# Optimization experiments

Hardware: AMD Instinct MI355X
Metric: run time of the kernel (lower is better)

Reference implementation:

```python
"""One inference step of a 4-layer hybrid decoder trunk for two request groups that share all weights.

Layer i uses token mixer (i mod 2): even layers use native sparse attention (NSA: compressed-block,
selected-block top-k with gathered blocks, sliding-window), odd layers use the Griffin RG-LRU recurrent block.
Every layer is then followed by a causal ConvFFN (gated GeLU MLP with a width-3 causal depthwise convolution
between the up-projection and the activation). Normalisation is DeepNorm post-LayerNorm
x <- LN(alpha*x + f(x)). After the channel mixer a Gemma-3n style per-layer input embedding is added:
x <- x + sigmoid(x W_gate) * (p[i] W_proj). No positional encoding is added to attention scores (NoPE).

Inputs
  x_prompt (BATCH, SEQ, D_MODEL)             positions 0..SEQ-1
  x_sample (DEC_BATCH, DEC_SEQ, D_MODEL)     positions PAST_LEN..PAST_LEN+DEC_SEQ-1
  cache_nsa_kv (N_ATTN_LAYERS, n_pool_pages, PAGE_SIZE, 4, KV_GROUPS, HEAD_DIM)
      paged past rows [k_cmp, v_cmp, k_sel, v_sel]
  cache_nsa_win (N_ATTN_LAYERS, DEC_BATCH, min(WINDOW, PAST_LEN), 2, KV_GROUPS, HEAD_DIM)  [k_win, v_win]
  state_rglru_h (N_REC_LAYERS, DEC_BATCH, D_RNN)
  state_rglru_conv (N_REC_LAYERS, DEC_BATCH, RG_CONV - 1, D_RNN)
  state_ffn_conv (DEPTH, DEC_BATCH, FFN_CONV - 1, 2 * D_FF)
  page_table (DEC_BATCH, PAST_LEN // PAGE_SIZE) int32
  p_prompt (DEPTH, BATCH, SEQ, D_PLE), p_sample (DEPTH, DEC_BATCH, DEC_SEQ, D_PLE)
  weights (see setup_inputs)

Returns the tuple
  (y_prompt (BATCH, SEQ, D_MODEL),
   y_sample (DEC_BATCH, DEC_SEQ, D_MODEL),
   kv_rows_prompt (N_ATTN_LAYERS, BATCH, SEQ, 4, KV_GROUPS, HEAD_DIM),
   kv_rows_sample (N_ATTN_LAYERS, DEC_BATCH, DEC_SEQ, 4, KV_GROUPS, HEAD_DIM),
   win_prompt (N_ATTN_LAYERS, BATCH, min(WINDOW, SEQ), 2, KV_GROUPS, HEAD_DIM),
   win_sample (N_ATTN_LAYERS, DEC_BATCH, min(WINDOW, PAST_LEN), 2, KV_GROUPS, HEAD_DIM),
   rglru_h_prompt (N_REC_LAYERS, BATCH, D_RNN), rglru_h_sample (N_REC_LAYERS, DEC_BATCH, D_RNN),
   rglru_conv_prompt (N_REC_LAYERS, BATCH, RG_CONV - 1, D_RNN),
   rglru_conv_sample (N_REC_LAYERS, DEC_BATCH, RG_CONV - 1, D_RNN),
   ffn_conv_prompt (DEPTH, BATCH, FFN_CONV - 1, 2 * D_FF),
   ffn_conv_sample (DEPTH, DEC_BATCH, FFN_CONV - 1, 2 * D_FF))
"""
import jax, jax.numpy as jnp
from jax import lax

D_MODEL = 1024
BATCH = 8
SEQ = 2048
DEPTH = 4
DEC_BATCH = 128
DEC_SEQ = 4
PAST_LEN = 2048
PAGE_SIZE = 128

N_MIXERS = 2
N_ATTN_LAYERS = (DEPTH + 1) // 2
N_REC_LAYERS = DEPTH // 2
N_HEADS = 16
HEAD_DIM = D_MODEL // N_HEADS
KV_GROUPS = 2
HEADS_PER_GROUP = N_HEADS // KV_GROUPS
CMP_BLOCK = 32
CMP_STRIDE = 16
CMP_HIDDEN = 256
SEL_BLOCK = 64
SEL_TOPK = 16
WINDOW = 512
Q_BLOCK = 64
NSA_Q_COLS = N_HEADS * HEAD_DIM
NSA_KV_COLS = 6 * KV_GROUPS * HEAD_DIM
NSA_IN_COLS = NSA_Q_COLS + NSA_KV_COLS + 3 * N_HEADS
ATTN_SCALE = HEAD_DIM ** -0.5
FORCE_SCORE = 1e6
NEG_INF = -1e30
D_RNN = D_MODEL
RG_BLOCKS = 4
RG_BLOCK_DIM = D_RNN // RG_BLOCKS
RG_CONV = 4
RG_C = 8.0
D_FF = 3 * D_MODEL
FFN_CONV = 3
D_PLE = 256
ALPHA = (2 * DEPTH) ** 0.25
BETA = (8 * DEPTH) ** -0.25
LN_EPS = 1e-5


def layer_norm(x, g, b):
    xf = x.astype(jnp.float32)
    mu = jnp.mean(xf, axis=-1, keepdims=True)
    var = jnp.mean(jnp.square(xf - mu), axis=-1, keepdims=True)
    y = (xf - mu) * lax.rsqrt(var + LN_EPS) * g.astype(jnp.float32) + b.astype(jnp.float32)
    return y.astype(x.dtype)


def masked_softmax(s, mask):
    s = jnp.where(mask, s, NEG_INF)
    m = jnp.max(s, axis=-1, keepdims=True)
    e = jnp.where(mask, jnp.exp(s - m), 0.0)
    return e / jnp.maximum(jnp.sum(e, axis=-1, keepdims=True), 1e-30)


def causal_dwconv(u, w, b, prev):
    K = w.shape[0]
    T = u.shape[1]
    ext = jnp.concatenate([prev.astype(u.dtype), u], axis=1)
    out = b + ext[:, 0:T] * w[0]
    for k in range(1, K):
        out = out + ext[:, k:k + T] * w[k]
    return out, ext[:, T:]


def nsa_project(x, w_in):
    B, T, _ = x.shape
    proj = x @ w_in
    q = proj[..., :NSA_Q_COLS].reshape(B, T, KV_GROUPS, HEADS_PER_GROUP, HEAD_DIM)
    kv = proj[..., NSA_Q_COLS:NSA_Q_COLS + NSA_KV_COLS].reshape(B, T, 6, KV_GROUPS, HEAD_DIM)
    gates = jax.nn.sigmoid(proj[..., NSA_Q_COLS + NSA_KV_COLS:]).reshape(B, T, KV_GROUPS, HEADS_PER_GROUP, 3)
    return q, kv, gates


def compress(rows, pe, w1, b1, w2):
    nc = (rows.shape[1] - CMP_BLOCK) // CMP_STRIDE + 1
    idx = jnp.arange(nc)[:, None] * CMP_STRIDE + jnp.arange(CMP_BLOCK)[None, :]
    blk = rows[:, idx] + pe[:, None, :]
    hid = jax.nn.gelu(jnp.einsum('bclgd,ldh->bcgh', blk, w1) + b1)
    return jnp.einsum('bcgh,hd->bcgd', hid, w2)


def nsa_keys(rows, cmp):
    pe, w1, b1, w2 = cmp
    B, Tk = rows.shape[:2]
    kc = compress(rows[:, :, 0], pe[0], w1[0], b1[0], w2[0])
    vc = compress(rows[:, :, 1], pe[1], w1[1], b1[1], w2[1])
    nc = kc.shape[1]
    c_start = jnp.arange(nc) * CMP_STRIDE
    c_end = c_start + (CMP_BLOCK - 1)
    ns = -(-Tk // SEL_BLOCK)
    b_start = jnp.arange(ns) * SEL_BLOCK
    overlap = ((c_start[:, None] < b_start[None, :] + SEL_BLOCK)
               & (c_end[:, None] >= b_start[None, :])).astype(jnp.float32)
    sel = jnp.pad(rows[:, :, 2:4], ((0, 0), (0, ns * SEL_BLOCK - Tk), (0, 0), (0, 0), (0, 0)))
    sel = sel.reshape(B, ns, SEL_BLOCK, 2, KV_GROUPS, HEAD_DIM).transpose(3, 0, 4, 1, 2, 5)
    return (kc, vc, c_end, sel[0], sel[1], overlap)


def nsa_attend(q, gates, q_pos, ctx, kw, vw, w_pos):
    kc, vc, c_end, ks, vs, overlap = ctx
    B, Q = q.shape[:2]
    ns = ks.shape[2]
    f32 = jnp.float32
    s_c = jnp.einsum('bqghd,bcgd->bghqc', q, kc).astype(f32) * ATTN_SCALE
    p_c = masked_softmax(s_c, c_end[None, :] <= q_pos[:, None])
    o_c = jnp.einsum('bghqc,bcgd->bqghd', p_c.astype(vc.dtype), vc)
    imp = jnp.einsum('bghqc,cn->bgqn', p_c, overlap)
    blk = jnp.arange(ns)[None, :]
    cur = (q_pos // SEL_BLOCK)[:, None]
    imp = jnp.where((blk == 0) | (blk == cur) | (blk == cur - 1), FORCE_SCORE, imp)
    imp = jnp.where(blk > cur, -1.0, imp)
    n_top = min(SEL_TOPK, ns)
    _, idx = lax.top_k(imp, n_top)
    bi = jnp.arange(B)[:, None, None, None]
    gi = jnp.arange(KV_GROUPS)[None, :, None, None]
    k_sel = ks[bi, gi, idx].reshape(B, KV_GROUPS, Q, n_top * SEL_BLOCK, HEAD_DIM)
    v_sel = vs[bi, gi, idx].reshape(B, KV_GROUPS, Q, n_top * SEL_BLOCK, HEAD_DIM)
    s_pos = (idx[..., None] * SEL_BLOCK + jnp.arange(SEL_BLOCK)).reshape(B, KV_GROUPS, Q, n_top * SEL_BLOCK)
    s_s = jnp.einsum('bqghd,bgqkd->bghqk', q, k_sel).astype(f32) * ATTN_SCALE
    p_s = masked_softmax(s_s, (s_pos <= q_pos[None, None, :, None])[:, :, None])
    o_s = jnp.einsum('bghqk,bgqkd->bqghd', p_s.astype(v_sel.dtype), v_sel)
    s_w = jnp.einsum('bqghd,bwgd->bghqw', q, kw).astype(f32) * ATTN_SCALE
    dist = q_pos[:, None] - w_pos[None, :]
    p_w = masked_softmax(s_w, (dist >= 0) & (dist <= WINDOW) & (w_pos[None, :] >= 0))
    o_w = jnp.einsum('bghqw,bwgd->bqghd', p_w.astype(vw.dtype), vw)
    g = gates.astype(o_c.dtype)
    return g[..., 0:1] * o_c + g[..., 1:2] * o_s + g[..., 2:3] * o_w


def nsa_prompt(x, w_in, w_out, cmp):
    B, T, _ = x.shape
    q, kv, gates = nsa_project(x, w_in)
    ctx = nsa_keys(kv[:, :, :4], cmp)
    kw_pad = jnp.pad(kv[:, :, 4:6], ((0, 0), (WINDOW, 0), (0, 0), (0, 0), (0, 0)))
    nb = T // Q_BLOCK
    qb = q.reshape(B, nb, Q_BLOCK, KV_GROUPS, HEADS_PER_GROUP, HEAD_DIM).swapaxes(0, 1)
    gb = gates.reshape(B, nb, Q_BLOCK, KV_GROUPS, HEADS_PER_GROUP, 3).swapaxes(0, 1)

    def block(args):
        qc, gc, c = args
        start = c * Q_BLOCK
        kwc = lax.dynamic_slice_in_dim(kw_pad, start, WINDOW + Q_BLOCK, axis=1)
        q_pos = start + jnp.arange(Q_BLOCK)
        w_pos = start - WINDOW + jnp.arange(WINDOW + Q_BLOCK)
        return nsa_attend(qc, gc, q_pos, ctx, kwc[:, :, 0], kwc[:, :, 1], w_pos)

    o = lax.map(block, (qb, gb, jnp.arange(nb)))
    o = o.swapaxes(0, 1).reshape(B, T, N_HEADS * HEAD_DIM)
    return o @ w_out, kv[:, :, :4], kv[:, T - min(WINDOW, T):, 4:6]


def nsa_sample(x, kv_pool, page_table, win_buf, w_in, w_out, cmp):
    B, S, _ = x.shape
    q, kv, gates = nsa_project(x, w_in)
    past = kv_pool[page_table]
    past = past.reshape(B, -1, 4, KV_GROUPS, HEAD_DIM)
    P = past.shape[1]
    rows = jnp.concatenate([past.astype(kv.dtype), kv[:, :, :4]], axis=1)
    ctx = nsa_keys(rows, cmp)
    Wb = win_buf.shape[1]
    kw = jnp.concatenate([win_buf.astype(kv.dtype), kv[:, :, 4:6]], axis=1)
    q_pos = P + jnp.arange(S)
    w_pos = P - Wb + jnp.arange(Wb + S)
    o = nsa_attend(q, gates, q_pos, ctx, kw[:, :, 0], kw[:, :, 1], w_pos)
    return o.reshape(B, S, N_HEADS * HEAD_DIM) @ w_out, kv[:, :, :4], kw[:, S:]


def rglru_scan(x, h0, ga_w, ga_b, gx_w, gx_b, lam):
    B, T, _ = x.shape
    f32 = jnp.float32
    xb = x.reshape(B, T, RG_BLOCKS, RG_BLOCK_DIM)
    r = jax.nn.sigmoid((jnp.einsum('btnc,ncd->btnd', xb, ga_w).reshape(B, T, D_RNN) + ga_b).astype(f32))
    i = jax.nn.sigmoid((jnp.einsum('btnc,ncd->btnd', xb, gx_w).reshape(B, T, D_RNN) + gx_b).astype(f32))
    log_a = -RG_C * r * jax.nn.softplus(-lam.astype(f32))
    a = jnp.exp(log_a)
    u = jnp.sqrt(-jnp.expm1(2.0 * log_a)) * i * x.astype(f32)

    def step(h, au):
        a_t, u_t = au
        h = a_t * h + u_t
        return h, h

    h_last, hs = lax.scan(step, h0.astype(f32), (a.swapaxes(0, 1), u.swapaxes(0, 1)))
    return hs.swapaxes(0, 1).astype(x.dtype), h_last.astype(h0.dtype)


def rglru_block(x, h0, conv_prev, w_in, conv_w, conv_b, ga_w, ga_b, gx_w, gx_b, lam, w_out):
    u = x @ w_in
    gate_br, rec_br = u[..., :D_RNN], u[..., D_RNN:]
    rec, conv_state = causal_dwconv(rec_br, conv_w, conv_b, conv_prev)
    h, h_last = rglru_scan(rec, h0, ga_w, ga_b, gx_w, gx_b, lam)
    return (h * jax.nn.gelu(gate_br)) @ w_out, h_last, conv_state


def conv_ffn(x, prev, w_up, conv_w, conv_b, w_down):
    u, state = causal_dwconv(x @ w_up, conv_w, conv_b, prev)
    return (jax.nn.gelu(u[..., :D_FF]) * u[..., D_FF:]) @ w_down, state


def layer_tail(x, mix, ffn_prev, p, ln_mg, ln_mb, ln_fg, ln_fb, w_up, conv_w, conv_b, w_down, w_proj, w_gate):
    h = layer_norm(ALPHA * x + mix, ln_mg, ln_mb)
    f, ffn_state = conv_ffn(h, ffn_prev, w_up, conv_w, conv_b, w_down)
    h = layer_norm(ALPHA * h + f, ln_fg, ln_fb)
    return h + jax.nn.sigmoid(h @ w_gate) * (p @ w_proj), ffn_state


def setup_inputs(seed: int = 0) -> dict:
    key = jax.random.key(seed)
    keys = iter(jax.random.split(key, 64))

    def nrm(shape, scale):
        return jax.random.normal(next(keys), shape, jnp.float32) * scale

    n_pages = PAST_LEN // PAGE_SIZE
    n_pool = (DEC_BATCH * n_pages * 5) // 4
    win_buf = min(WINDOW, PAST_LEN)
    A, R = N_ATTN_LAYERS, N_REC_LAYERS
    x_prompt = nrm((BATCH, SEQ, D_MODEL), 1.0)
    x_sample = nrm((DEC_BATCH, DEC_SEQ, D_MODEL), 1.0)
    cache_nsa_kv = nrm((A, n_pool, PAGE_SIZE, 4, KV_GROUPS, HEAD_DIM), 1.0)
    cache_nsa_win = nrm((A, DEC_BATCH, win_buf, 2, KV_GROUPS, HEAD_DIM), 1.0)
    state_rglru_h = nrm((R, DEC_BATCH, D_RNN), 0.5)
    state_rglru_conv = nrm((R, DEC_BATCH, RG_CONV - 1, D_RNN), 1.0)
    state_ffn_conv = nrm((DEPTH, DEC_BATCH, FFN_CONV - 1, 2 * D_FF), 1.0)
    page_table = jax.random.permutation(next(keys), n_pool)[:DEC_BATCH * n_pages]
    page_table = page_table.reshape(DEC_BATCH, n_pages).astype(jnp.int32)
    p_prompt = nrm((DEPTH, BATCH, SEQ, D_PLE), 1.0)
    p_sample = nrm((DEPTH, DEC_BATCH, DEC_SEQ, D_PLE), 1.0)
    u = jax.random.uniform(next(keys), (R, D_RNN), jnp.float32, 0.9, 0.999)
    s = u ** (1.0 / RG_C)
    rg_lambda = jnp.log(s) - jnp.log1p(-s)
    return {
        'x_prompt': x_prompt,
        'x_sample': x_sample,
        'cache_nsa_kv': cache_nsa_kv,
        'cache_nsa_win': cache_nsa_win,
        'state_rglru_h': state_rglru_h,
        'state_rglru_conv': state_rglru_conv,
        'state_ffn_conv': state_ffn_conv,
        'page_table': page_table,
        'p_prompt': p_prompt,
        'p_sample': p_sample,
        'nsa_w_in': nrm((A, D_MODEL, NSA_IN_COLS), D_MODEL ** -0.5),
        'nsa_w_out': nrm((A, N_HEADS * HEAD_DIM, D_MODEL), BETA * (N_HEADS * HEAD_DIM) ** -0.5),
        'nsa_cmp_pe': nrm((A, 2, CMP_BLOCK, HEAD_DIM), 0.1),
        'nsa_cmp_w1': nrm((A, 2, CMP_BLOCK, HEAD_DIM, CMP_HIDDEN), (CMP_BLOCK * HEAD_DIM) ** -0.5),
        'nsa_cmp_b1': nrm((A, 2, CMP_HIDDEN), 0.01),
        'nsa_cmp_w2': nrm((A, 2, CMP_HIDDEN, HEAD_DIM), CMP_HIDDEN ** -0.5),
        'rg_w_in': nrm((R, D_MODEL, 2 * D_RNN), D_MODEL ** -0.5),
        'rg_conv_w': nrm((R, RG_CONV, D_RNN), RG_CONV ** -0.5),
        'rg_conv_b': nrm((R, D_RNN), 0.01),
        'rg_gate_a_w': nrm((R, RG_BLOCKS, RG_BLOCK_DIM, RG_BLOCK_DIM), RG_BLOCK_DIM ** -0.5),
        'rg_gate_a_b': nrm((R, D_RNN), 0.01),
        'rg_gate_x_w': nrm((R, RG_BLOCKS, RG_BLOCK_DIM, RG_BLOCK_DIM), RG_BLOCK_DIM ** -0.5),
        'rg_gate_x_b': nrm((R, D_RNN), 0.01),
        'rg_lambda': rg_lambda,
        'rg_w_out': nrm((R, D_RNN, D_MODEL), BETA * D_RNN ** -0.5),
        'ffn_w_up': nrm((DEPTH, D_MODEL, 2 * D_FF), D_MODEL ** -0.5),
        'ffn_conv_w': nrm((DEPTH, FFN_CONV, 2 * D_FF), FFN_CONV ** -0.5),
        'ffn_conv_b': nrm((DEPTH, 2 * D_FF), 0.01),
        'ffn_w_down': nrm((DEPTH, D_FF, D_MODEL), BETA * D_FF ** -0.5),
        'ln_mix_g': 1.0 + nrm((DEPTH, D_MODEL), 0.05),
        'ln_mix_b': nrm((DEPTH, D_MODEL), 0.02),
        'ln_ffn_g': 1.0 + nrm((DEPTH, D_MODEL), 0.05),
        'ln_ffn_b': nrm((DEPTH, D_MODEL), 0.02),
        'ple_w_proj': nrm((DEPTH, D_PLE, D_MODEL), 0.5 * D_PLE ** -0.5),
        'ple_w_gate': nrm((DEPTH, D_MODEL, D_MODEL), D_MODEL ** -0.5),
    }


def reference(x_prompt, x_sample, cache_nsa_kv, cache_nsa_win, state_rglru_h, state_rglru_conv,
              state_ffn_conv, page_table, p_prompt, p_sample,
              nsa_w_in, nsa_w_out, nsa_cmp_pe, nsa_cmp_w1, nsa_cmp_b1, nsa_cmp_w2,
              rg_w_in, rg_conv_w, rg_conv_b, rg_gate_a_w, rg_gate_a_b, rg_gate_x_w, rg_gate_x_b,
              rg_lambda, rg_w_out,
              ffn_w_up, ffn_conv_w, ffn_conv_b, ffn_w_down,
              ln_mix_g, ln_mix_b, ln_ffn_g, ln_ffn_b, ple_w_proj, ple_w_gate):
    xp, xs = x_prompt, x_sample
    bp = xp.shape[0]
    kv_p, kv_s, win_p, win_s = [], [], [], []
    h_p, h_s, rc_p, rc_s = [], [], [], []
    fc_p, fc_s = [], []
    for i in range(DEPTH):
        j = i // N_MIXERS
        if i % N_MIXERS == 0:
            cmp = (nsa_cmp_pe[j], nsa_cmp_w1[j], nsa_cmp_b1[j], nsa_cmp_w2[j])
            mix_p, rows_p, wnd_p = nsa_prompt(xp, nsa_w_in[j], nsa_w_out[j], cmp)
            mix_s, rows_s, wnd_s = nsa_sample(xs, cache_nsa_kv[j], page_table, cache_nsa_win[j],
                                              nsa_w_in[j], nsa_w_out[j], cmp)
            kv_p.append(rows_p)
            kv_s.append(rows_s)
            win_p.append(wnd_p)
            win_s.append(wnd_s)
        else:
            rg = (rg_w_in[j], rg_conv_w[j], rg_conv_b[j], rg_gate_a_w[j], rg_gate_a_b[j],
                  rg_gate_x_w[j], rg_gate_x_b[j], rg_lambda[j], rg_w_out[j])
            h0 = jnp.zeros((bp, D_RNN), jnp.float32)
            c0 = jnp.zeros((bp, RG_CONV - 1, D_RNN), xp.dtype)
            mix_p, hl_p, cs_p = rglru_block(xp, h0, c0, *rg)
            mix_s, hl_s, cs_s = rglru_block(xs, state_rglru_h[j], state_rglru_conv[j], *rg)
            h_p.append(hl_p)
            h_s.append(hl_s)
            rc_p.append(cs_p)
            rc_s.append(cs_s)
        tail = (ln_mix_g[i], ln_mix_b[i], ln_ffn_g[i], ln_ffn_b[i], ffn_w_up[i], ffn_conv_w[i],
                ffn_conv_b[i], ffn_w_down[i], ple_w_proj[i], ple_w_gate[i])
        f0 = jnp.zeros((bp, FFN_CONV - 1, 2 * D_FF), xp.dtype)
        xp, fs_p = layer_tail(xp, mix_p, f0, p_prompt[i], *tail)
        xs, fs_s = layer_tail(xs, mix_s, state_ffn_conv[i], p_sample[i], *tail)
        fc_p.append(fs_p)
        fc_s.append(fs_s)
    return (xp, xs,
            jnp.stack(kv_p), jnp.stack(kv_s),
            jnp.stack(win_p), jnp.stack(win_s),
            jnp.stack(h_p), jnp.stack(h_s),
            jnp.stack(rc_p), jnp.stack(rc_s),
            jnp.stack(fc_p), jnp.stack(fc_s))
```

## Files before the change

kernel.hip:

```cpp
#include <hip/hip_runtime.h>
#include <cstdio>
#include <cstdint>

#ifndef MK_ONE_LAUNCH
#define MK_ONE_LAUNCH 1
#endif
#ifndef PROBE_MASK
#define PROBE_MASK 0ull
#endif

#define LAS __attribute__((address_space(3)))
#define GAS __attribute__((address_space(1)))
typedef unsigned short bf16_t;
typedef short bf16x8 __attribute__((ext_vector_type(8)));
typedef short s16x4 __attribute__((ext_vector_type(4)));
typedef float f32x4 __attribute__((ext_vector_type(4)));
typedef float f32x2 __attribute__((ext_vector_type(2)));
typedef float f32x16 __attribute__((ext_vector_type(16)));
typedef unsigned u32x4 __attribute__((ext_vector_type(4)));
typedef unsigned u32x2 __attribute__((ext_vector_type(2)));

constexpr int D = 1024, BATCH = 8, SEQ = 2048, DEPTH = 4, DECB = 128, DECS = 4, PAST = 2048, PAGE = 128;
constexpr int MP = BATCH * SEQ, MS = DECB * DECS, MT = MP + MS;
constexpr int NPOOL = 2560, NPAGES = 16;
constexpr int DFF = 3072, DPLE = 256;
constexpr int NSA_N = 1840, NSA_NP = 2048;
constexpr float ALPHA = 1.6817928305074290f;
constexpr float LN_EPS = 1e-5f;
constexpr float QSCALE = 0.125f * 1.4426950408889634f;

constexpr size_t O_YP = 0;
constexpr size_t O_YS = O_YP + (size_t)MP * D;
constexpr size_t O_KVP = O_YS + (size_t)MS * D;
constexpr size_t O_KVS = O_KVP + (size_t)2 * MP * 512;
constexpr size_t O_WINP = O_KVS + (size_t)2 * MS * 512;
constexpr size_t O_WINS = O_WINP + (size_t)2 * BATCH * 512 * 256;
constexpr size_t O_HP = O_WINS + (size_t)2 * DECB * 512 * 256;
constexpr size_t O_HS = O_HP + (size_t)2 * BATCH * D;
constexpr size_t O_RCP = O_HS + (size_t)2 * DECB * D;
constexpr size_t O_RCS = O_RCP + (size_t)2 * BATCH * 3 * D;
constexpr size_t O_FCP = O_RCS + (size_t)2 * DECB * 3 * D;
constexpr size_t O_FCS = O_FCP + (size_t)4 * BATCH * 2 * 6144;
constexpr size_t O_END = O_FCS + (size_t)4 * DECB * 2 * 6144;
static_assert(O_END == 78053376, "output size");

constexpr size_t MiB = 1u << 20;
constexpr size_t WS_CTL = 0, CTL_ZERO_BYTES = 1 * MiB;
constexpr size_t WS_W_NSA_IN = 2 * MiB;
constexpr size_t WS_W_NSA_OUT = WS_W_NSA_IN + 8 * MiB;
constexpr size_t WS_W_CMP1 = WS_W_NSA_OUT + 4 * MiB;
constexpr size_t WS_W_CMP2 = WS_W_CMP1 + 4 * MiB;
constexpr size_t WS_W_RG_IN = WS_W_CMP2 + 1 * MiB;
constexpr size_t WS_W_RG_G = WS_W_RG_IN + 8 * MiB;
constexpr size_t WS_W_RG_OUT = WS_W_RG_G + 2 * MiB;
constexpr size_t WS_W_UP = WS_W_RG_OUT + 4 * MiB;
constexpr size_t WS_W_DOWN = WS_W_UP + 48 * MiB;
constexpr size_t WS_W_PROJ = WS_W_DOWN + 24 * MiB;
constexpr size_t WS_W_GATE = WS_W_PROJ + 2 * MiB;
constexpr size_t WS_B1PART = WS_W_GATE + 8 * MiB;
constexpr size_t WS_X32 = WS_B1PART + 1 * MiB;
constexpr size_t WS_XB = WS_X32 + 66 * MiB;
constexpr size_t WS_PB = WS_XB + 33 * MiB;
constexpr size_t WS_PP = WS_PB + 33 * MiB;
constexpr size_t WS_CS = WS_PP + 132 * MiB;
constexpr size_t WS_HIDS = WS_CS + 257 * MiB;
constexpr size_t WS_KCS = WS_HIDS + 64 * MiB;
constexpr size_t WS_QB = WS_KCS + 16 * MiB;
constexpr size_t WS_KV6 = WS_QB + 33 * MiB;
constexpr size_t WS_KVS = WS_KV6 + 25 * MiB;
constexpr size_t WS_G32 = WS_KVS + 1 * MiB;
constexpr size_t WS_HIDP = WS_G32 + 4 * MiB;
constexpr size_t WS_KCP = WS_HIDP + 2 * MiB;
constexpr size_t WS_OB = WS_KCP + 1 * MiB;
constexpr size_t WS_PRE = WS_OB + 33 * MiB;
constexpr size_t WS_H32 = WS_PRE + 66 * MiB;
constexpr size_t WS_HB = WS_H32 + 66 * MiB;
constexpr size_t WS_U = WS_HB + 33 * MiB;
constexpr size_t WS_ACT = WS_U + 198 * MiB;
constexpr size_t WS_GG = WS_ACT + 99 * MiB;
constexpr size_t WS_RECB = WS_GG + 33 * MiB;
constexpr size_t WS_REC = WS_RECB + 33 * MiB;
constexpr size_t WS_AA = WS_REC + 33 * MiB;
constexpr size_t WS_UU = WS_AA + 66 * MiB;
constexpr size_t WS_CA = WS_UU + 66 * MiB;
constexpr size_t WS_CH = WS_CA + 1 * MiB;
constexpr size_t WS_HG = WS_CH + 1 * MiB;
constexpr size_t WS_SPT = WS_HG + 33 * MiB;
constexpr size_t WS_END = WS_SPT + 1 * MiB;

constexpr int CW_BAR = 4096;

constexpr int RING_BYTES = 131072;
constexpr int LDSCTL_OFF = RING_BYTES, MISC_OFF = LDSCTL_OFF + 320;
constexpr int LDS_B1P_OFF = RING_BYTES + 1024;
constexpr int LDS_BYTES = 147456;
constexpr int NWAVES = 8;

__device__ __forceinline__ unsigned f2bf(float f) { unsigned u = __builtin_bit_cast(unsigned, f); return (u + 0x7fffu + ((u >> 16) & 1u)) >> 16; }
__device__ __forceinline__ unsigned pk2(float lo, float hi) { return f2bf(lo) | (f2bf(hi) << 16); }
__device__ __forceinline__ float bf2f(unsigned short h) { return __builtin_bit_cast(float, (unsigned)h << 16); }
__device__ __forceinline__ float bflo(unsigned w) { return __builtin_bit_cast(float, w << 16); }
__device__ __forceinline__ float bfhi(unsigned w) { return __builtin_bit_cast(float, w & 0xffff0000u); }
__device__ __forceinline__ float sigm(float x) { return 1.f / (1.f + __expf(-x)); }
__device__ __forceinline__ float gelu_t(float x) { const float u = 0.7978845608028654f * (x + 0.044715f * x * x * x); return x / (1.f + __expf(-2.f * u)); }
__device__ __forceinline__ float ex2(float x) { return __builtin_amdgcn_exp2f(x); }
__device__ __forceinline__ void unpack8(const u32x4& w, float (&f)[8]) { f[0] = bflo(w.x); f[1] = bfhi(w.x); f[2] = bflo(w.y); f[3] = bfhi(w.y); f[4] = bflo(w.z); f[5] = bfhi(w.z); f[6] = bflo(w.w); f[7] = bfhi(w.w); }
__device__ __forceinline__ int make_tid(int wave) { unsigned ones = ~0u; asm volatile("" : "+s"(ones)); asm volatile("" : "+s"(wave)); return wave * 64 + (int)__builtin_amdgcn_mbcnt_hi(ones, __builtin_amdgcn_mbcnt_lo(ones, 0u)); }
#define LDS_WAIT() asm volatile("s_waitcnt lgkmcnt(0)" ::: "memory")
#define VM_WAIT() asm volatile("s_waitcnt vmcnt(0)" ::: "memory")

namespace pg8 {
constexpr int BM = 256, BK = 64, HALF = 128, HTB = HALF * BK * 2, STAGE_BYTES = 8 * HTB, NXCD = 8, WGM = 8;
__host__ __device__ __forceinline__ int lds_byte(int r, int c) { const int st = (r >> 4) * 2 + (c >> 5), rr = r & 15, cc = c & 31, ob = rr * 64 + cc * 2; return st * 1024 + (ob ^ (((ob >> 9) & 1) << 5)); }
__host__ __device__ __forceinline__ void stage_rc(int b, int& R, int& C) { const int st = b / 1024, sb = b % 1024, swz = sb ^ (((sb >> 9) & 1) << 5); R = (st >> 1) * 16 + swz / 64; C = (st & 1) * 32 + (swz % 64) / 2; }
__host__ __device__ __forceinline__ int perm32(int rho) { const int n = rho >> 4, i = rho & 15; return 8 * (i >> 2) + 4 * n + (i & 3); }

struct Unit { int pm, pn; long aoff, boff; };
struct Gemm { const bf16_t* A; const bf16_t* Bt; int lda, ldb, K; };

struct Sched {
    int nM, nN, nwg, G, c;
    long a_tile, b_tile;
    int a_pn_mul; long a_pn_bytes;
    int b_pm_mul; long b_pm_bytes;
    __device__ void init(int nM_, int nN_, int G_, int c_, int lda, int ldb) {
        nM = nM_; nN = nN_; nwg = nM * nN; G = G_; c = c_; a_tile = (long)BM * lda * 2; b_tile = (long)BM * ldb * 2;
        a_pn_mul = 0; a_pn_bytes = 0; b_pm_mul = 0; b_pm_bytes = 0; }
    __device__ static constexpr int rmul(int div) { return (65536 + div - 1) / div; }
    __device__ bool next(int i, Unit& u) const {
        const long L = (long)i * G + c; if (L >= nwg) return false;
        int wgid = (int)L; { const int q = nwg / NXCD, r = nwg % NXCD, xcd = wgid % NXCD, off = wgid / NXCD; wgid = (xcd < r ? xcd * (q + 1) : r * (q + 1) + (xcd - r) * q) + off; }
        const int nig = WGM * nN, gid = wgid / nig, fm = gid * WGM, gsz = (nM - fm) < WGM ? (nM - fm) : WGM;
        u.pm = fm + ((wgid % nig) % gsz); u.pn = (wgid % nig) / gsz;
        u.aoff = (long)u.pm * a_tile + (long)((u.pn * a_pn_mul) >> 16) * a_pn_bytes; u.boff = (long)u.pn * b_tile + (long)((u.pm * b_pm_mul) >> 16) * b_pm_bytes;
        return true; }
};

template <class Epi>
__device__ __forceinline__ void gemm_phase(LAS unsigned char* lds, const Gemm g, const Sched& S, const Epi& E, int tid_in) {
    const int tid = tid_in, wid = __builtin_amdgcn_readfirstlane(tid >> 6), lane = tid & 63, wr = wid >> 2, wc = wid & 3, fr = lane & 15, fq = lane >> 4;
    int K_ = g.K; asm volatile("" : "+s"(K_));
    const int K = K_, nt = K / BK;
    unsigned voffA, voffB;
    { int R, C; stage_rc(tid * 16, R, C); const int Rb = (R & ~31) + perm32(R & 31); voffA = (unsigned)(R * g.lda + C) * 2u; voffB = (unsigned)(Rb * g.ldb + C) * 2u; }
    const size_t piecevoffA = (size_t)64 * g.lda * 2, piecevoffB = (size_t)64 * g.ldb * 2;
    const size_t kstep = (size_t)(BK * 2);
    const size_t hstepA = (size_t)HALF * g.lda * 2, hstepB = (size_t)HALF * g.ldb * 2;
    const unsigned ldsw = (unsigned)wid * 1024u;
    const int aoff = lds_byte(wr * 64 + fr, fq * 8), boff = lds_byte(wc * 32 + fr, fq * 8);
#define PG8_SA(b, h) (((b) * 2 + (h)) * HTB)
#define PG8_SB(b, h) ((4 + (b) * 2 + (h)) * HTB)
#define PG8_STAGE_(bufoff, gbase, voff, piece) do { \
        __builtin_amdgcn_global_load_lds((const unsigned*)((const char*)(gbase) + (voff)), (LAS unsigned*)(lds + (bufoff) + ldsw), 16, 0, 0); \
        __builtin_amdgcn_global_load_lds((const unsigned*)((const char*)(gbase) + (piece) + (voff)), (LAS unsigned*)(lds + (bufoff) + ldsw + 8192), 16, 0, 0); } while (0)
#define PG8_STAGE(bufoff, gbase, voff) PG8_STAGE_(bufoff, gbase, voff, piece##voff)
#define PG8_LDA(dst, b, h) do { _Pragma("unroll") for (int m = 0; m < 4; ++m) _Pragma("unroll") for (int k = 0; k < 2; ++k) dst[m][k] = *(const LAS bf16x8*)(lds + PG8_SA(b, h) + aoff + m * 2048 + k * 1024); } while (0)
#define PG8_LDB(dst, b, h) do { _Pragma("unroll") for (int n = 0; n < 2; ++n) _Pragma("unroll") for (int k = 0; k < 2; ++k) dst[n][k] = *(const LAS bf16x8*)(lds + PG8_SB(b, h) + boff + n * 2048 + k * 1024); } while (0)
#define PG8_MMA(ai, bj, At, Bt) do { __builtin_amdgcn_s_setprio(1); _Pragma("unroll") for (int m = 0; m < 4; ++m) _Pragma("unroll") for (int n = 0; n < 2; ++n) _Pragma("unroll") for (int k = 0; k < 2; ++k) \
        acc[ai][bj][m][n] = __builtin_amdgcn_mfma_f32_16x16x32_bf16(Bt[n][k], At[m][k], acc[ai][bj][m][n], 0, 0, 0); __builtin_amdgcn_s_setprio(0); } while (0)
#define PG8_WAIT_V(n) asm volatile("s_waitcnt vmcnt(" #n ")" ::: "memory")
#define PG8_WAIT_L(n) asm volatile("s_waitcnt lgkmcnt(" #n ")" ::: "memory")
#define PG8_BAR __builtin_amdgcn_s_barrier()
#define PG8_SCHED __builtin_amdgcn_sched_barrier(0)
    Unit cur, nxt; int ui = 0;
    if (!S.next(0, cur)) return;
    f32x4 acc[2][2][4][2];
#pragma unroll
    for (int a = 0; a < 2; ++a)
#pragma unroll
        for (int b = 0; b < 2; ++b)
#pragma unroll
            for (int m = 0; m < 4; ++m)
#pragma unroll
                for (int n = 0; n < 2; ++n) acc[a][b][m][n] = (f32x4){0.f, 0.f, 0.f, 0.f};
    bf16x8 At[4][2], B0[2][2], B1[2][2];
    const char* cA = (const char*)g.A + cur.aoff; const char* cB = (const char*)g.Bt + cur.boff;
    PG8_STAGE(PG8_SB(0, 0), cB, voffB); PG8_STAGE(PG8_SB(0, 1), cB + hstepB, voffB); PG8_STAGE(PG8_SA(0, 0), cA, voffA); PG8_STAGE(PG8_SA(0, 1), cA + hstepA, voffA);
    if (wr == 1) PG8_BAR;
    PG8_WAIT_V(2); PG8_BAR;
    PG8_STAGE(PG8_SB(1, 0), cB + kstep, voffB); PG8_STAGE(PG8_SA(1, 0), cA + kstep, voffA); PG8_STAGE(PG8_SB(1, 1), cB + hstepB + kstep, voffB);
    PG8_WAIT_V(6); PG8_BAR;
    for (;;) {
        const bool has_next = S.next(ui + 1, nxt);
        const char* nA = has_next ? (const char*)g.A + nxt.aoff : cA; const char* nB = has_next ? (const char*)g.Bt + nxt.boff : cB;
        for (int t = 0; t < nt; t += 2) {
            const bool last = (t == nt - 2);
            const char* a1 = cA + (size_t)(t + 1) * kstep;
            const char* a2 = last ? nA : cA + (size_t)(t + 2) * kstep; const char* b2 = last ? nB : cB + (size_t)(t + 2) * kstep;
            const char* a3 = a2 + kstep; const char* b3 = b2 + kstep;
            PG8_LDB(B0, 0, 0); PG8_LDB(B1, 0, 1); PG8_SCHED; PG8_LDA(At, 0, 0); PG8_STAGE(PG8_SA(1, 1), a1 + hstepA, voffA);
            PG8_WAIT_V(8); PG8_WAIT_L(0); PG8_BAR; PG8_MMA(0, 0, At, B0); PG8_MMA(0, 1, At, B1); PG8_BAR; PG8_SCHED;
            PG8_LDA(At, 0, 1); PG8_STAGE(PG8_SB(0, 0), b2, voffB); PG8_STAGE(PG8_SB(0, 1), b2 + hstepB, voffB); PG8_STAGE(PG8_SA(0, 0), a2, voffA);
            PG8_WAIT_V(8); PG8_WAIT_L(0); PG8_BAR; PG8_MMA(1, 0, At, B0); PG8_MMA(1, 1, At, B1); PG8_BAR; PG8_SCHED;
            PG8_LDB(B0, 1, 0); PG8_LDB(B1, 1, 1); PG8_SCHED; PG8_LDA(At, 1, 0); PG8_STAGE(PG8_SA(0, 1), a2 + hstepA, voffA);
            PG8_WAIT_V(8); PG8_WAIT_L(0); PG8_BAR; PG8_MMA(0, 0, At, B0); PG8_MMA(0, 1, At, B1); PG8_BAR; PG8_SCHED;
            PG8_LDA(At, 1, 1); PG8_STAGE(PG8_SB(1, 0), b3, voffB); PG8_STAGE(PG8_SB(1, 1), b3 + hstepB, voffB); PG8_STAGE(PG8_SA(1, 0), a3, voffA);
            PG8_WAIT_V(8); PG8_WAIT_L(0); PG8_BAR; PG8_MMA(1, 0, At, B0); PG8_MMA(1, 1, At, B1); PG8_BAR; PG8_SCHED;
        }
        if (wr == 0) PG8_BAR;
        E(acc, cur, wr, wc, fr, fq);
        if (!has_next) break;
#pragma unroll
        for (int a = 0; a < 2; ++a)
#pragma unroll
            for (int b = 0; b < 2; ++b)
#pragma unroll
                for (int m = 0; m < 4; ++m)
#pragma unroll
                    for (int n = 0; n < 2; ++n) acc[a][b][m][n] = (f32x4){0.f, 0.f, 0.f, 0.f};
        cur = nxt; cA = nA; cB = nB; ++ui;
        if (wr == 1) PG8_BAR;
    }
    PG8_WAIT_V(0);
    PG8_BAR;
#undef PG8_SA
#undef PG8_SB
#undef PG8_STAGE
#undef PG8_STAGE_
#undef PG8_LDA
#undef PG8_LDB
#undef PG8_MMA
#undef PG8_WAIT_V
#undef PG8_WAIT_L
#undef PG8_BAR
#undef PG8_SCHED
}

__device__ __forceinline__ u32x4 pack8(const f32x4& v0, const f32x4& v1) { u32x4 w; w.x = pk2(v0[0], v0[1]); w.y = pk2(v0[2], v0[3]); w.z = pk2(v1[0], v1[1]); w.w = pk2(v1[2], v1[3]); return w; }
#define EPI_PIECES(...) \
    _Pragma("unroll") for (int ai = 0; ai < 2; ++ai) _Pragma("unroll") for (int m = 0; m < 4; ++m) { const int rowU = u.pm * BM + ai * HALF + m * 16; (void)rowU; \
        _Pragma("unroll") for (int bj = 0; bj < 2; ++bj) { const f32x4 v0 = acc[ai][bj][m][0], v1 = acc[ai][bj][m][1]; (void)v0; (void)v1; __VA_ARGS__ } \
        asm volatile("" ::: "memory"); }
#define ST_F32X8(ptr, a, b) do { *(f32x4*)(ptr) = (a); *(f32x4*)((ptr) + 16) = (b); } while (0)

template <bool BA> struct EpiBf16G {
    bf16_t* O; int ldc; const LAS float* bias; int bias_pm_shift;
    __device__ __forceinline__ void operator()(const f32x4 (&acc)[2][2][4][2], const Unit& u, int wr, int wc, int fr, int fq) const {
        const LAS float* bp0 = BA ? bias + (u.pm >> bias_pm_shift) * 256 + wc * 32 + 8 * fq : nullptr;
        const unsigned lo = (unsigned)(((wr * 64 + fr) * ldc + wc * 32 + 8 * fq) * 2);
        EPI_PIECES(
            char* op = (char*)O + ((size_t)rowU * ldc + u.pn * BM + bj * HALF) * 2;
            f32x4 a = v0; f32x4 b = v1;
            if (BA) { const LAS float* bp = bp0 + bj * HALF;
                _Pragma("unroll") for (int e = 0; e < 4; ++e) { a[e] = gelu_t(a[e] + bp[e]); b[e] = gelu_t(b[e] + bp[4 + e]); } }
            *(u32x4*)(op + lo) = pack8(a, b); )
    }
};

struct EpiNsaIn {
    bf16_t* QB; bf16_t* KV6; bf16_t* KVS; float* G32; float* out; int j;
    __device__ __forceinline__ void operator()(const f32x4 (&acc)[2][2][4][2], const Unit& u, int wr, int wc, int fr, int fq) const {
        const bool samp = u.pm >= MP / BM; const int rowL = wr * 64 + fr, colL = wc * 32 + 8 * fq;
        if (u.pn < 4) {
            const unsigned lo = (unsigned)((rowL * 1024 + colL) * 2);
            EPI_PIECES( char* op = (char*)QB + ((size_t)rowU * 1024 + u.pn * BM + bj * HALF) * 2; *(u32x4*)(op + lo) = pack8(v0 * QSCALE, v1 * QSCALE); )
        } else if (u.pn < 7) {
            const int gg = wc >> 1, d = (wc & 1) * 32 + 8 * fq;
            if (!samp) {
                const int b = u.pm >> 3; const bool wintail = (u.pm & 7) >= 6;
                const unsigned lo_kv = (unsigned)(((gg * 2048 + rowL) * 64 + d) * 2), lo_o = (unsigned)((rowL * 512 + colL) * 4), lo_w = (unsigned)((rowL * 256 + colL) * 4);
                EPI_PIECES(
                    const int kc0 = u.pn * BM + bj * HALF - 1024, comp = kc0 >> 7, tU = rowU & 2047;
                    char* kp = (char*)KV6 + ((size_t)((comp * 8 + b) * 2 * 2048 + tU) * 64) * 2; *(u32x4*)(kp + lo_kv) = pack8(v0, v1);
                    if (comp < 4) { char* op = (char*)(out + O_KVP) + ((size_t)((j * BATCH + b) * SEQ + tU) * 512 + kc0) * 4; ST_F32X8(op + lo_o, v0, v1); }
                    else if (wintail) { char* op = (char*)(out + O_WINP) + ((size_t)((j * BATCH + b) * 512 + (tU - (SEQ - 512))) * 256 + (kc0 - 512)) * 4; ST_F32X8(op + lo_w, v0, v1); } )
            } else {
                const unsigned lo_s = (unsigned)((rowL * 768 + colL) * 2), lo_o = (unsigned)((rowL * 512 + colL) * 4), lo_w = (unsigned)((((rowL >> 2) * 512 + (rowL & 3)) * 256 + colL) * 4);
                EPI_PIECES(
                    const int kc0 = u.pn * BM + bj * HALF - 1024, comp = kc0 >> 7, srU = rowU - MP;
                    char* sp = (char*)KVS + ((size_t)srU * 768 + kc0) * 2; *(u32x4*)(sp + lo_s) = pack8(v0, v1);
                    if (comp < 4) { char* op = (char*)(out + O_KVS) + ((size_t)(j * MS + srU) * 512 + kc0) * 4; ST_F32X8(op + lo_o, v0, v1); }
                    else { char* op = (char*)(out + O_WINS) + ((size_t)((j * DECB + (srU >> 2)) * 512 + 508) * 256 + (kc0 - 512)) * 4; ST_F32X8(op + lo_w, v0, v1); } )
            }
        } else {
            const unsigned lo = (unsigned)((rowL * 48 + colL) * 4);
            if (colL < 48) {
#pragma unroll
                for (int ai = 0; ai < 2; ++ai)
#pragma unroll
                    for (int m = 0; m < 4; ++m) { const int rowU = u.pm * BM + ai * HALF + m * 16; char* op = (char*)G32 + (size_t)rowU * 48 * 4;
                        f32x4 a = acc[ai][0][m][0], b = acc[ai][0][m][1];
#pragma unroll
                        for (int e = 0; e < 4; ++e) { a[e] = sigm(a[e]); b[e] = sigm(b[e]); }
                        ST_F32X8(op + lo, a, b); }
            }
        }
    }
};

struct EpiResid {
    const float* base; float* pre;
    __device__ __forceinline__ void operator()(const f32x4 (&acc)[2][2][4][2], const Unit& u, int wr, int wc, int fr, int fq) const {
        const unsigned lo = (unsigned)(((wr * 64 + fr) * D + wc * 32 + 8 * fq) * 4);
        EPI_PIECES(
            const size_t uo = ((size_t)rowU * D + u.pn * BM + bj * HALF) * 4; const char* bp = (const char*)base + uo; char* op = (char*)pre + uo;
            const f32x4 b0 = *(const f32x4*)(bp + lo), b1 = *(const f32x4*)(bp + lo + 16);
            ST_F32X8(op + lo, b0 * ALPHA + v0, b1 * ALPHA + v1); )
    }
};

struct EpiUp {
    bf16_t* U; float* out; int layer;
    __device__ __forceinline__ void operator()(const f32x4 (&acc)[2][2][4][2], const Unit& u, int wr, int wc, int fr, int fq) const {
        const bool samp = u.pm >= MP / BM; const int rowL = wr * 64 + fr, colL = wc * 32 + 8 * fq;
        const unsigned lo = (unsigned)((rowL * 6144 + colL) * 2);
        EPI_PIECES(
            const int ncU = bj * DFF + u.pn * 128;
            char* op = (char*)U + ((size_t)rowU * 6144 + ncU) * 2; *(u32x4*)(op + lo) = pack8(v0, v1);
            if (!samp) { if ((u.pm & 7) == 7 && ai == 1 && m == 3 && rowL >= 64 + 14) { const int b = u.pm >> 3, tt = rowL - (64 + 14);
                    float* o = out + O_FCP + ((size_t)(layer * BATCH + b) * 2 + tt) * 6144 + ncU + colL; ST_F32X8((char*)o, v0, v1); } }
            else { const int sr = rowU - MP + rowL, b = sr >> 2, s = sr & 3;
                if (s >= 2) { float* o = out + O_FCS + ((size_t)(layer * DECB + b) * 2 + (s - 2)) * 6144 + ncU + colL; ST_F32X8((char*)o, v0, v1); } } )
    }
};

struct EpiPle {
    const float* h2; const bf16_t* pp; float* x32; bf16_t* xb; float* out; int last;
    __device__ __forceinline__ void operator()(const f32x4 (&acc)[2][2][4][2], const Unit& u, int wr, int wc, int fr, int fq) const {
        const unsigned le = (unsigned)((wr * 64 + fr) * D + wc * 32 + 8 * fq);
        EPI_PIECES(
            const size_t ue = (size_t)rowU * D + u.pn * BM + bj * HALF;
            const char* hp = (const char*)h2 + ue * 4; const char* ppp = (const char*)pp + ue * 2;
            const f32x4 h0 = *(const f32x4*)(hp + le * 4), h1 = *(const f32x4*)(hp + le * 4 + 16); const u32x4 pw = *(const u32x4*)(ppp + le * 2);
            f32x4 r0; f32x4 r1;
            r0[0] = h0[0] + sigm(v0[0]) * bflo(pw.x); r0[1] = h0[1] + sigm(v0[1]) * bfhi(pw.x); r0[2] = h0[2] + sigm(v0[2]) * bflo(pw.y); r0[3] = h0[3] + sigm(v0[3]) * bfhi(pw.y);
            r1[0] = h1[0] + sigm(v1[0]) * bflo(pw.z); r1[1] = h1[1] + sigm(v1[1]) * bfhi(pw.z); r1[2] = h1[2] + sigm(v1[2]) * bflo(pw.w); r1[3] = h1[3] + sigm(v1[3]) * bfhi(pw.w);
            if (last) { char* op = (char*)(out + O_YP) + ue * 4; ST_F32X8(op + le * 4, r0, r1); }
            else { char* xp = (char*)x32 + ue * 4; ST_F32X8(xp + le * 4, r0, r1); char* bp = (char*)xb + ue * 2; *(u32x4*)(bp + le * 2) = pack8(r0, r1); } )
    }
};

struct EpiRgIn {
    bf16_t* GG; bf16_t* RECB; float* out; int j;
    __device__ __forceinline__ void operator()(const f32x4 (&acc)[2][2][4][2], const Unit& u, int wr, int wc, int fr, int fq) const {
        const bool samp = u.pm >= MP / BM; const int rowL = wr * 64 + fr, colL = wc * 32 + 8 * fq;
        const unsigned lo = (unsigned)((rowL * D + colL) * 2);
        if (u.pn < 4) {
            EPI_PIECES( char* op = (char*)GG + ((size_t)rowU * D + u.pn * BM + bj * HALF) * 2; f32x4 a = v0; f32x4 b = v1;
                _Pragma("unroll") for (int e = 0; e < 4; ++e) { a[e] = gelu_t(a[e]); b[e] = gelu_t(b[e]); }
                *(u32x4*)(op + lo) = pack8(a, b); )
        } else {
            EPI_PIECES(
                const int cU = (u.pn - 4) * BM + bj * HALF;
                char* op = (char*)RECB + ((size_t)rowU * D + cU) * 2; *(u32x4*)(op + lo) = pack8(v0, v1);
                if (!samp) { if ((u.pm & 7) == 7 && ai == 1 && m == 3 && rowL >= 64 + 13) { const int b = u.pm >> 3, tt = rowL - (64 + 13);
                        float* o = out + O_RCP + ((size_t)(j * BATCH + b) * 3 + tt) * D + cU + colL; ST_F32X8((char*)o, v0, v1); } }
                else { const int sr = rowU - MP + rowL, b = sr >> 2, s = sr & 3;
                    if (s >= 1) { float* o = out + O_RCS + ((size_t)(j * DECB + b) * 3 + (s - 1)) * D + cU + colL; ST_F32X8((char*)o, v0, v1); } } )
        }
    }
};

struct EpiRgGate {
    const bf16_t* REC; const float* ga_b; const float* gx_b; const float* spt; float* AA; float* UU;
    __device__ __forceinline__ void operator()(const f32x4 (&acc)[2][2][4][2], const Unit& u, int wr, int wc, int fr, int fq) const {
        const int cU = (u.pn >> 1) * 256 + (u.pn & 1) * 128, cL = wc * 32 + 8 * fq;
        const unsigned lo4 = (unsigned)(((wr * 64 + fr) * D + cL) * 4), lo2 = lo4 >> 1;
        float gab[8], gxb[8], sp[8];
#pragma unroll
        for (int e = 0; e < 8; ++e) { gab[e] = ga_b[cU + cL + e]; gxb[e] = gx_b[cU + cL + e]; sp[e] = spt[cU + cL + e]; }
        constexpr float L2E = 1.4426950408889634f;
#pragma unroll
        for (int ai = 0; ai < 2; ++ai)
#pragma unroll
            for (int m = 0; m < 4; ++m) { const size_t ue = (size_t)(u.pm * BM + ai * HALF + m * 16) * D + cU;
                float rec[8]; unpack8(*(const u32x4*)((const char*)REC + ue * 2 + lo2), rec);
                f32x4 av[2], uv[2];
#pragma unroll
                for (int e = 0; e < 8; ++e) { const float pa = acc[ai][0][m][e >> 2][e & 3] + gab[e], px = acc[ai][1][m][e >> 2][e & 3] + gxb[e];
                    const float r = __builtin_amdgcn_rcpf(1.f + ex2(-L2E * pa)), ig = __builtin_amdgcn_rcpf(1.f + ex2(-L2E * px));
                    const float t = sp[e] * r, a = ex2(t), a2 = ex2(2.f * t);
                    av[e >> 2][e & 3] = a; uv[e >> 2][e & 3] = __builtin_amdgcn_sqrtf(fmaxf(1.f - a2, 0.f)) * ig * rec[e]; }
                char* ap = (char*)AA + ue * 4; char* up = (char*)UU + ue * 4;
                ST_F32X8(ap + lo4, av[0], av[1]); ST_F32X8(up + lo4, uv[0], uv[1]);
                asm volatile("" ::: "memory"); }
    }
};
}

#define XB_TMO      128
#define XB_XCNT(j)  (256  + 64 * (j))
#define XB_XSUB(j)  (1280 + 64 * (j))
#define XB_XGEN(j)  (2304 + 64 * (j))
#define XB_TOP      3328
#define XB_TOPGEN   3392
#define XCD_BAR_WORDS 3456
#define XB_SPIN_CAP (1u << 18)
__device__ __forceinline__ unsigned xb_ld(unsigned* p)              { return __hip_atomic_load(p, __ATOMIC_RELAXED, __HIP_MEMORY_SCOPE_AGENT); }
__device__ __forceinline__ unsigned xb_add(unsigned* p, unsigned v) { return __hip_atomic_fetch_add(p, v, __ATOMIC_RELAXED, __HIP_MEMORY_SCOPE_AGENT); }
__device__ __forceinline__ unsigned xb_xcc_id() { return (unsigned)__builtin_amdgcn_s_getreg((3 << 11) | 20) & 0xFu; }
#define XB_SPIN(cond, bar) do { unsigned _sp = 0; while (cond) { __builtin_amdgcn_s_sleep(1); \
    if ((++_sp & 255u) == 0u) { if (xb_ld(&(bar)[XB_TMO])) break; if (_sp > XB_SPIN_CAP) { atomicAdd(&(bar)[XB_TMO], 1u); break; } } } } while (0)
struct XcdBarrier { unsigned* bar; unsigned x; volatile LAS unsigned* st; };
__device__ __forceinline__ XcdBarrier xcd_barrier_post(unsigned* bar, volatile LAS unsigned* st, int tid) {
    XcdBarrier b; b.bar = bar; b.x = xb_xcc_id(); b.st = st;
    if (tid == 0) (void)xb_add(&bar[XB_XCNT(b.x)], 1u);
    return b;
}
__device__ __forceinline__ void xcd_barrier_complete(unsigned* bar, unsigned x, unsigned& nloc, unsigned& nx) {
    const unsigned G = gridDim.x * gridDim.y * gridDim.z;
    unsigned sum, cnt, mine, sp = 0u;
    for (;;) {
        sum = 0u; cnt = 0u; mine = 0u;
#pragma unroll
        for (unsigned j = 0; j < 16; ++j) { const unsigned c = xb_ld(&bar[XB_XCNT(j)]); sum += c; cnt += (c > 0u) ? 1u : 0u; mine = (j == x) ? c : mine; }
        if (sum == G) break;
        __builtin_amdgcn_s_sleep(1);
        if ((++sp & 255u) == 0u) { if (xb_ld(&bar[XB_TMO])) break; if (sp > XB_SPIN_CAP) { atomicAdd(&bar[XB_TMO], 1u); break; } }
    }
    nloc = mine > 0u ? mine : 1u; nx = cnt > 0u ? cnt : 1u;
}
__device__ __forceinline__ void xcd_barrier(const XcdBarrier& b, int tid) {
    asm volatile("s_waitcnt vmcnt(0)" ::: "memory");
    __syncthreads();
    if (tid == 0) {
        unsigned* bar = b.bar;
        __builtin_amdgcn_s_waitcnt(0);
        unsigned nloc = b.st[0], nx = b.st[1];
        if (nloc == 0u) { xcd_barrier_complete(bar, b.x, nloc, nx); b.st[0] = nloc; b.st[1] = nx; }
        const unsigned old = xb_add(&bar[XB_XSUB(b.x)], 1u);
        const unsigned gen = old / nloc;
        if (old + 1u == (gen + 1u) * nloc) {
            __builtin_amdgcn_fence(__ATOMIC_RELEASE, "agent");
            asm volatile("s_waitcnt vmcnt(0)" ::: "memory");
            const unsigned og = xb_add(&bar[XB_TOP], 1u);
            const unsigned tg = og / nx;
            if (og + 1u == (tg + 1u) * nx) xb_add(&bar[XB_TOPGEN], 1u);
            else XB_SPIN(xb_ld(&bar[XB_TOPGEN]) == tg, bar);
            __builtin_amdgcn_fence(__ATOMIC_ACQUIRE, "agent");
            xb_add(&bar[XB_XGEN(b.x)], 1u);
            asm volatile("s_waitcnt vmcnt(0)" ::: "memory");
        } else {
            XB_SPIN(xb_ld(&bar[XB_XGEN(b.x)]) == gen, bar);
            __builtin_amdgcn_fence(__ATOMIC_ACQUIRE, "agent");
            asm volatile("s_waitcnt vmcnt(0)" ::: "memory");
        }
    }
    __syncthreads();
}

struct Args { const void* in[35]; float* out; unsigned char* ws; int ph_lo, ph_hi; };
struct Frame {
    LAS unsigned char* lds; int tid, lane, wave, vcu, G;
    unsigned char* ws; float* out;
};
__device__ __forceinline__ float wave_sum(float v) {
#pragma unroll
    for (int o = 1; o < 64; o <<= 1) v += __shfl_xor(v, o);
    return v;
}

__device__ __forceinline__ const void* in_ptr(int k) {
    const void* const __attribute__((address_space(4)))* p = (const void* const __attribute__((address_space(4)))*)__builtin_amdgcn_kernarg_segment_ptr();
    asm volatile("" : "+s"(k));
    return p[k];
}
__device__ __forceinline__ void tr_item(const float* W, int ldw, int k0, int n_src0, int n_valid, bf16_t* WT, int ldt, int dst_row0, LAS float* scr, int lane) {
#pragma unroll 8
    for (int i = 0; i < 32; ++i) { const int kk = 2 * i + (lane >> 5), nn = lane & 31; scr[kk * 33 + nn] = (nn < n_valid) ? W[(size_t)(k0 + kk) * ldw + n_src0 + nn] : 0.f; }
    LDS_WAIT(); asm volatile("" ::: "memory");
    const int c = lane & 7;
#pragma unroll
    for (int jj = 0; jj < 4; ++jj) { const int n = (lane >> 3) + 8 * jj; const LAS float* s = scr + (8 * c) * 33 + n;
        u32x4 o; o.x = pk2(s[0 * 33], s[1 * 33]); o.y = pk2(s[2 * 33], s[3 * 33]); o.z = pk2(s[4 * 33], s[5 * 33]); o.w = pk2(s[6 * 33], s[7 * 33]);
        *(u32x4*)(WT + (size_t)(dst_row0 + n) * ldt + k0 + 8 * c) = o; }
    LDS_WAIT(); asm volatile("" ::: "memory");
}

__device__ __forceinline__ void p0_prologue(Frame& F) {
    unsigned char* ws = F.ws;
    LAS float* scr = (LAS float*)(F.lds + F.wave * 16384);
    const int gw = F.vcu * NWAVES + F.wave, NGW = F.G * NWAVES, lane = F.lane;
    constexpr int I_NSA_IN = 16 * 64, I_SQ = 16 * 32, I_CMP1 = 32 * 8, I_CMP2 = 4 * 2, I_RG_IN = 16 * 64, I_RG_G = 4 * 8, I_UP = 16 * 192, I_DOWN = 48 * 32, I_PROJ = 4 * 32;
    constexpr int NITEMS = 2 * I_NSA_IN + 2 * I_SQ + 4 * I_CMP1 + 4 * I_CMP2 + 2 * I_RG_IN + 16 * I_RG_G + 2 * I_SQ + 4 * I_UP + 4 * I_DOWN + 4 * I_PROJ + 4 * I_SQ;
    for (int it = gw; it < NITEMS; it += NGW) {
        int r = it;
        if (r < 2 * I_NSA_IN) { const int j = r / I_NSA_IN, q = r % I_NSA_IN, kb = q / 64, nb = q % 64; const int nv = NSA_N - 32 * nb;
            tr_item((const float*)in_ptr(10) + (size_t)j * 1024 * NSA_N, NSA_N, 64 * kb, 32 * nb, nv < 0 ? 0 : (nv > 32 ? 32 : nv), (bf16_t*)(ws + WS_W_NSA_IN) + (size_t)j * NSA_NP * 1024, 1024, 32 * nb, scr, lane); continue; } r -= 2 * I_NSA_IN;
        if (r < 2 * I_SQ) { const int j = r / I_SQ, q = r % I_SQ, kb = q / 32, nb = q % 32;
            tr_item((const float*)in_ptr(11) + (size_t)j * 1024 * 1024, 1024, 64 * kb, 32 * nb, 32, (bf16_t*)(ws + WS_W_NSA_OUT) + (size_t)j * 1024 * 1024, 1024, 32 * nb, scr, lane); continue; } r -= 2 * I_SQ;
        if (r < 4 * I_CMP1) { const int mt = r / I_CMP1, q = r % I_CMP1, kb = q / 8, nb = q % 8;
            tr_item((const float*)in_ptr(13) + (size_t)mt * 2048 * 256, 256, 64 * kb, 32 * nb, 32, (bf16_t*)(ws + WS_W_CMP1) + (size_t)mt * 256 * 2048, 2048, 32 * nb, scr, lane); continue; } r -= 4 * I_CMP1;
        if (r < 4 * I_CMP2) { const int mt = r / I_CMP2, q = r % I_CMP2, kb = q / 2, nb = q % 2;
            tr_item((const float*)in_ptr(15) + (size_t)mt * 256 * 64, 64, 64 * kb, 32 * nb, 32, (bf16_t*)(ws + WS_W_CMP2) + (size_t)mt * 64 * 256, 256, 32 * nb, scr, lane); continue; } r -= 4 * I_CMP2;
        if (r < 2 * I_RG_IN) { const int j = r / I_RG_IN, q = r % I_RG_IN, kb = q / 64, nb = q % 64;
            tr_item((const float*)in_ptr(16) + (size_t)j * 1024 * 2048, 2048, 64 * kb, 32 * nb, 32, (bf16_t*)(ws + WS_W_RG_IN) + (size_t)j * 2048 * 1024, 1024, 32 * nb, scr, lane); continue; } r -= 2 * I_RG_IN;
        if (r < 16 * I_RG_G) { const int mt = r / I_RG_G, q = r % I_RG_G, kb = q / 8, nt = q % 8; const int j = mt >> 3, src = (mt >> 2) & 1, nb = mt & 3;
            const float* W = (const float*)in_ptr(src ? 21 : 19) + (size_t)(j * 4 + nb) * 256 * 256;
            tr_item(W, 256, 64 * kb, 32 * nt, 32, (bf16_t*)(ws + WS_W_RG_G) + (size_t)j * 8 * 256 * 256, 256, (nb * 2 + nt / 4) * 256 + src * 128 + (nt % 4) * 32, scr, lane); continue; } r -= 16 * I_RG_G;
        if (r < 2 * I_SQ) { const int j = r / I_SQ, q = r % I_SQ, kb = q / 32, nb = q % 32;
            tr_item((const float*)in_ptr(24) + (size_t)j * 1024 * 1024, 1024, 64 * kb, 32 * nb, 32, (bf16_t*)(ws + WS_W_RG_OUT) + (size_t)j * 1024 * 1024, 1024, 32 * nb, scr, lane); continue; } r -= 2 * I_SQ;
        if (r < 4 * I_UP) { const int i = r / I_UP, q = r % I_UP, kb = q / 192, nt = q % 192; const int n0 = 32 * nt, half = n0 / DFF, within = n0 % DFF;
            tr_item((const float*)in_ptr(25) + (size_t)i * 1024 * 6144, 6144, 64 * kb, n0, 32, (bf16_t*)(ws + WS_W_UP) + (size_t)i * 6144 * 1024, 1024, (within / 128) * 256 + half * 128 + (within % 128), scr, lane); continue; } r -= 4 * I_UP;
        if (r < 4 * I_DOWN) { const int i = r / I_DOWN, q = r % I_DOWN, kb = q / 32, nb = q % 32;
            tr_item((const float*)in_ptr(28) + (size_t)i * 3072 * 1024, 1024, 64 * kb, 32 * nb, 32, (bf16_t*)(ws + WS_W_DOWN) + (size_t)i * 1024 * 3072, 3072, 32 * nb, scr, lane); continue; } r -= 4 * I_DOWN;
        if (r < 4 * I_PROJ) { const int i = r / I_PROJ, q = r % I_PROJ, kb = q / 32, nb = q % 32;
            tr_item((const float*)in_ptr(33) + (size_t)i * 256 * 1024, 1024, 64 * kb, 32 * nb, 32, (bf16_t*)(ws + WS_W_PROJ) + (size_t)i * 1024 * 256, 256, 32 * nb, scr, lane); continue; } r -= 4 * I_PROJ;
        { const int i = r / I_SQ, q = r % I_SQ, kb = q / 32, nb = q % 32;
            tr_item((const float*)in_ptr(34) + (size_t)i * 1024 * 1024, 1024, 64 * kb, 32 * nb, 32, (bf16_t*)(ws + WS_W_GATE) + (size_t)i * 1024 * 1024, 1024, 32 * nb, scr, lane); }
    }
    for (int m0 = 2 * gw; m0 < MT; m0 += 2 * NGW) {
        f32x4 v[2][4];
#pragma unroll
        for (int r = 0; r < 2; ++r) { const int m = m0 + r; const float* src = (m < MP) ? (const float*)in_ptr(0) + (size_t)m * D : (const float*)in_ptr(1) + (size_t)(m - MP) * D;
#pragma unroll
            for (int jj = 0; jj < 4; ++jj) v[r][jj] = *((const f32x4*)src + lane + 64 * jj); }
#pragma unroll
        for (int r = 0; r < 2; ++r) { const int m = m0 + r; float* x32 = (float*)(ws + WS_X32) + (size_t)m * D; bf16_t* xb = (bf16_t*)(ws + WS_XB) + (size_t)m * D;
#pragma unroll
            for (int jj = 0; jj < 4; ++jj) { *((f32x4*)x32 + lane + 64 * jj) = v[r][jj]; u32x2 w; w.x = pk2(v[r][jj][0], v[r][jj][1]); w.y = pk2(v[r][jj][2], v[r][jj][3]); *((u32x2*)xb + lane + 64 * jj) = w; } }
    }
    for (int r0 = 8 * gw; r0 < 4 * MT; r0 += 8 * NGW) {
        f32x4 v[8];
#pragma unroll
        for (int r = 0; r < 8; ++r) { const int rr = r0 + r, i = rr / MT, m = rr % MT;
            const float* src = (m < MP) ? (const float*)in_ptr(8) + ((size_t)i * MP + m) * DPLE : (const float*)in_ptr(9) + ((size_t)i * MS + (m - MP)) * DPLE;
            v[r] = *((const f32x4*)src + lane); }
#pragma unroll
        for (int r = 0; r < 8; ++r) { u32x2 w; w.x = pk2(v[r][0], v[r][1]); w.y = pk2(v[r][2], v[r][3]); *((u32x2*)((bf16_t*)(ws + WS_PB) + (size_t)(r0 + r) * DPLE) + lane) = w; }
    }
    { const int* pt = (const int*)in_ptr(7); const float* ckv = (const float*)in_ptr(2); bf16_t* cs = (bf16_t*)(ws + WS_CS);
      const int kv = lane >> 5, gg = (lane >> 4) & 1, c4 = lane & 15;
      for (int it = gw; it < 2 * DECB * NPAGES * 4; it += NGW) { const int qr = it & 3, ps = (it >> 2) & 15, b = (it >> 6) & 127, layer = it >> 13;
          const int page = pt[b * NPAGES + ps]; const float* srow = ckv + ((size_t)(layer * NPOOL + page) * PAGE + qr * 32) * 512;
          bf16_t* drow = cs + ((size_t)(((layer * 2 + kv) * DECB + b) * 2 + gg) * PAST + ps * 128 + qr * 32) * 64 + c4 * 4;
#pragma unroll
          for (int r0 = 0; r0 < 32; r0 += 8) { f32x4 v[8];
#pragma unroll
              for (int r = 0; r < 8; ++r) v[r] = *((const f32x4*)(srow + (size_t)(r0 + r) * 512) + lane);
#pragma unroll
              for (int r = 0; r < 8; ++r) { u32x2 w; w.x = pk2(v[r][0], v[r][1]); w.y = pk2(v[r][2], v[r][3]); *(u32x2*)(drow + (size_t)(r0 + r) * 64) = w; } } } }
    for (int o = F.vcu * 512 + F.tid; o < 2 * D; o += F.G * 512) ((float*)(ws + WS_SPT))[o] = -8.f * 1.4426950408889634f * log1pf(__expf(-((const float*)in_ptr(23))[o]));
    for (int it = gw; it < 4 * 4 * 32; it += NGW) { const int mt = it >> 7, hc = (it >> 5) & 3, sl = it & 31; const int h = hc * 64 + lane;
        const float* pe = (const float*)in_ptr(12) + (size_t)mt * 2048; const float* w1 = (const float*)in_ptr(13) + (size_t)mt * 2048 * 256;
        float s = 0.f;
#pragma unroll 8
        for (int k = 0; k < 64; ++k) { const int kk = sl * 64 + k; s += pe[kk] * w1[(size_t)kk * 256 + h]; }
        ((float*)(ws + WS_B1PART))[(mt * 32 + sl) * 256 + h] = s; }
    for (int jb = F.vcu; jb < 2 * DECB; jb += F.G) { const f32x4* src = (const f32x4*)in_ptr(3) + (size_t)jb * (512 * 64) + 4 * 64; f32x4* dst = (f32x4*)(F.out + O_WINS) + (size_t)jb * (512 * 64);
        for (int k0 = 0; k0 < 64; k0 += 8) { f32x4 v[8];
#pragma unroll
            for (int k = 0; k < 8; ++k) { const int idx = F.tid + 512 * (k0 + k); if (idx < 508 * 64) v[k] = src[idx]; }
#pragma unroll
            for (int k = 0; k < 8; ++k) { const int idx = F.tid + 512 * (k0 + k); if (idx < 508 * 64) dst[idx] = v[k]; } } }
}

__device__ __forceinline__ void load_b1p(Frame& F) {
    LAS float* tb = (LAS float*)(F.lds + LDS_B1P_OFF); const float* part = (const float*)(F.ws + WS_B1PART);
    for (int o = F.tid; o < 1024; o += 512) { const int mt = o >> 8, h = o & 255; float s = ((const float*)in_ptr(14))[o];
        for (int sl = 0; sl < 32; ++sl) s += part[(mt * 32 + sl) * 256 + h];
        tb[o] = s; }
    __syncthreads();
}

__device__ __forceinline__ void cmp_stage2(Frame& F, const bf16_t* hid, const bf16_t* w2t_base, int rows_per_mat, int nrows, bf16_t* outp) {
    const int gw = F.vcu * NWAVES + F.wave, NGW = F.G * NWAVES, lane = F.lane, r32 = lane & 31, hi = lane >> 5;
    for (int task = gw; task < nrows / 32; task += NGW) { const int R0 = task * 32; const bf16_t* w2t = w2t_base + (size_t)(R0 / rows_per_mat) * 64 * 256;
        f32x16 o0 = {0}, o1 = {0};
#pragma unroll 4
        for (int ks = 0; ks < 16; ++ks) {
            const bf16x8 hf = *(const bf16x8*)(hid + (size_t)(R0 + r32) * 256 + 16 * ks + 8 * hi);
            const bf16x8 w0 = *(const bf16x8*)(w2t + (size_t)r32 * 256 + 16 * ks + 8 * hi), w1 = *(const bf16x8*)(w2t + (size_t)(32 + r32) * 256 + 16 * ks + 8 * hi);
            o0 = __builtin_amdgcn_mfma_f32_32x32x16_bf16(w0, hf, o0, 0, 0, 0); o1 = __builtin_amdgcn_mfma_f32_32x32x16_bf16(w1, hf, o1, 0, 0, 0); }
        bf16_t* op = outp + (size_t)(R0 + r32) * 64;
#pragma unroll
        for (int k4 = 0; k4 < 4; ++k4) { u32x2 w; w.x = pk2(o0[4 * k4], o0[4 * k4 + 1]); w.y = pk2(o0[4 * k4 + 2], o0[4 * k4 + 3]); *(u32x2*)(op + 8 * k4 + 4 * hi) = w;
            u32x2 w2; w2.x = pk2(o1[4 * k4], o1[4 * k4 + 1]); w2.y = pk2(o1[4 * k4 + 2], o1[4 * k4 + 3]); *(u32x2*)(op + 32 + 8 * k4 + 4 * hi) = w2; } }
}

__device__ __forceinline__ void ln_phase(Frame& F, const float* pre, const float* g, const float* bta, float* h32, bf16_t* hb) {
    const int gw = F.vcu * NWAVES + F.wave, NGW = F.G * NWAVES, lane = F.lane;
    f32x4 gv[4], bv[4];
#pragma unroll
    for (int jj = 0; jj < 4; ++jj) { gv[jj] = *((const f32x4*)g + lane + 64 * jj); bv[jj] = *((const f32x4*)bta + lane + 64 * jj); }
    for (int m = gw; m < MT; m += NGW) {
        const f32x4* xr = (const f32x4*)(pre + (size_t)m * D) + lane; f32x4 v[4]; float s = 0.f;
#pragma unroll
        for (int jj = 0; jj < 4; ++jj) { v[jj] = xr[64 * jj]; s += (v[jj][0] + v[jj][1]) + (v[jj][2] + v[jj][3]); }
        const float mean = wave_sum(s) * (1.f / D); float s2 = 0.f;
#pragma unroll
        for (int jj = 0; jj < 4; ++jj) { v[jj] = v[jj] - mean; s2 += (v[jj][0] * v[jj][0] + v[jj][1] * v[jj][1]) + (v[jj][2] * v[jj][2] + v[jj][3] * v[jj][3]); }
        const float rstd = 1.f / sqrtf(wave_sum(s2) * (1.f / D) + LN_EPS);
#pragma unroll
        for (int jj = 0; jj < 4; ++jj) { const f32x4 y = v[jj] * rstd * gv[jj] + bv[jj]; *((f32x4*)(h32 + (size_t)m * D) + lane + 64 * jj) = y;
            u32x2 w; w.x = pk2(y[0], y[1]); w.y = pk2(y[2], y[3]); *((u32x2*)(hb + (size_t)m * D) + lane + 64 * jj) = w; }
    }
}


template <int NR> __device__ __forceinline__ void ffn_conv_rows(const bf16_t* U, bf16_t* ACT, int row0, int c, const float (&w)[2][3][8], const float (&bb)[2][8], float (&p2)[2][8], float (&p1)[2][8]) {
    u32x4 ua[NR], ub[NR];
#pragma unroll
    for (int r = 0; r < NR; ++r) { ua[r] = *(const u32x4*)(U + (size_t)(row0 + r) * 6144 + c); ub[r] = *(const u32x4*)(U + (size_t)(row0 + r) * 6144 + DFF + c); }
#pragma unroll
    for (int r = 0; r < NR; ++r) { float cur[2][8], res[8]; unpack8(ua[r], cur[0]); unpack8(ub[r], cur[1]);
#pragma unroll
        for (int e = 0; e < 8; ++e) {
            const float xa = bb[0][e] + p2[0][e] * w[0][0][e] + p1[0][e] * w[0][1][e] + cur[0][e] * w[0][2][e];
            const float xb = bb[1][e] + p2[1][e] * w[1][0][e] + p1[1][e] * w[1][1][e] + cur[1][e] * w[1][2][e];
            res[e] = gelu_t(xa) * xb; p2[0][e] = p1[0][e]; p1[0][e] = cur[0][e]; p2[1][e] = p1[1][e]; p1[1][e] = cur[1][e]; }
        u32x4 o; o.x = pk2(res[0], res[1]); o.y = pk2(res[2], res[3]); o.z = pk2(res[4], res[5]); o.w = pk2(res[6], res[7]);
        *(u32x4*)(ACT + (size_t)(row0 + r) * DFF + c) = o; }
}
__device__ __forceinline__ void ffn_conv_phase(Frame& F, const bf16_t* U, const float* cw, const float* cb, const float* state  , bf16_t* ACT) {
    const int gt = F.vcu * 512 + F.tid, NT = F.G * 512;
    constexpr int CG = DFF / 8;
    constexpr int NPI = (MP / 16) * CG;
    constexpr int NSI = DECB * CG;
    for (int it = gt; it < NPI + NSI; it += NT) {
        const bool samp = it >= NPI; const int q = samp ? it - NPI : it; const int cg = q % CG, rc = q / CG, c = cg * 8;
        float w[2][3][8], bb[2][8];
#pragma unroll
        for (int h = 0; h < 2; ++h) {
#pragma unroll
            for (int k = 0; k < 3; ++k) { const f32x4 a = *(const f32x4*)(cw + (size_t)k * 6144 + h * DFF + c), b = *(const f32x4*)(cw + (size_t)k * 6144 + h * DFF + c + 4);
#pragma unroll
                for (int e = 0; e < 4; ++e) { w[h][k][e] = a[e]; w[h][k][4 + e] = b[e]; } }
            const f32x4 a = *(const f32x4*)(cb + h * DFF + c), b = *(const f32x4*)(cb + h * DFF + c + 4);
#pragma unroll
            for (int e = 0; e < 4; ++e) { bb[h][e] = a[e]; bb[h][4 + e] = b[e]; } }
        float p2[2][8], p1[2][8];
        if (!samp) { const int row0 = rc * 16, t0 = row0 & 2047;
#pragma unroll
            for (int h = 0; h < 2; ++h) {
                if (t0 == 0) {
#pragma unroll
                    for (int e = 0; e < 8; ++e) { p2[h][e] = 0.f; p1[h][e] = 0.f; } }
                else { unpack8(*(const u32x4*)(U + (size_t)(row0 - 2) * 6144 + h * DFF + c), p2[h]); unpack8(*(const u32x4*)(U + (size_t)(row0 - 1) * 6144 + h * DFF + c), p1[h]); } }
            ffn_conv_rows<8>(U, ACT, row0, c, w, bb, p2, p1); ffn_conv_rows<8>(U, ACT, row0 + 8, c, w, bb, p2, p1); }
        else { const int row0 = MP + rc * 4;
#pragma unroll
            for (int h = 0; h < 2; ++h) { const float* s0 = state + ((size_t)rc * 2 + 0) * 6144 + h * DFF + c; const float* s1 = state + ((size_t)rc * 2 + 1) * 6144 + h * DFF + c;
#pragma unroll
                for (int e = 0; e < 8; ++e) { p2[h][e] = s0[e]; p1[h][e] = s1[e]; } }
            ffn_conv_rows<4>(U, ACT, row0, c, w, bb, p2, p1); }
    }
}

__device__ __forceinline__ void rg_conv_phase(Frame& F, const bf16_t* RECB, const float* cw  , const float* cb, const float* state  , bf16_t* REC) {
    const int gt = F.vcu * 512 + F.tid, NT = F.G * 512;
    constexpr int CG = D / 8; constexpr int NPI = (MP / 16) * CG, NSI = DECB * CG;
    for (int it = gt; it < NPI + NSI; it += NT) {
        const bool samp = it >= NPI; const int q = samp ? it - NPI : it; const int cg = q % CG, rc = q / CG, c = cg * 8;
        float w[4][8], bb[8];
#pragma unroll
        for (int k = 0; k < 4; ++k) {
#pragma unroll
            for (int e = 0; e < 8; ++e) w[k][e] = cw[k * D + c + e]; }
#pragma unroll
        for (int e = 0; e < 8; ++e) bb[e] = cb[c + e];
        float p3[8], p2[8], p1[8]; int row0, nrows;
        if (!samp) { row0 = rc * 16; nrows = 16; const int t0 = row0 & 2047;
            if (t0 == 0) {
#pragma unroll
                for (int e = 0; e < 8; ++e) { p3[e] = 0.f; p2[e] = 0.f; p1[e] = 0.f; } }
            else { unpack8(*(const u32x4*)(RECB + (size_t)(row0 - 3) * D + c), p3); unpack8(*(const u32x4*)(RECB + (size_t)(row0 - 2) * D + c), p2); unpack8(*(const u32x4*)(RECB + (size_t)(row0 - 1) * D + c), p1); } }
        else { row0 = MP + rc * 4; nrows = 4;
#pragma unroll
            for (int e = 0; e < 8; ++e) { p3[e] = state[((size_t)rc * 3 + 0) * D + c + e]; p2[e] = state[((size_t)rc * 3 + 1) * D + c + e]; p1[e] = state[((size_t)rc * 3 + 2) * D + c + e]; } }
        for (int r = 0; r < nrows; ++r) {
            float cur[8], res[8]; unpack8(*(const u32x4*)(RECB + (size_t)(row0 + r) * D + c), cur);
#pragma unroll
            for (int e = 0; e < 8; ++e) { res[e] = bb[e] + p3[e] * w[0][e] + p2[e] * w[1][e] + p1[e] * w[2][e] + cur[e] * w[3][e]; p3[e] = p2[e]; p2[e] = p1[e]; p1[e] = cur[e]; }
            u32x4 o; o.x = pk2(res[0], res[1]); o.y = pk2(res[2], res[3]); o.z = pk2(res[4], res[5]); o.w = pk2(res[6], res[7]);
            *(u32x4*)(REC + (size_t)(row0 + r) * D + c) = o; }
    }
}

__device__ __forceinline__ void scan1_phase(Frame& F, const float* AA, const float* UU, float* CA, float* CH) {
    for (int it = F.vcu; it < BATCH * 32 * 2; it += F.G) { const int bc = it >> 1, c = (it & 1) * 512 + F.tid; const int b = bc >> 5, ch = bc & 31;
        const size_t r0 = (size_t)b * SEQ + ch * 64; float a = 1.f, h = 0.f;
#pragma unroll
        for (int t0 = 0; t0 < 64; t0 += 16) { float at[16], ut[16];
#pragma unroll
            for (int t = 0; t < 16; ++t) { at[t] = AA[(r0 + t0 + t) * D + c]; ut[t] = UU[(r0 + t0 + t) * D + c]; }
#pragma unroll
            for (int t = 0; t < 16; ++t) { h = at[t] * h + ut[t]; a *= at[t]; } }
        CA[(size_t)bc * D + c] = a; CH[(size_t)bc * D + c] = h; }
}
__device__ __forceinline__ void scan2_phase(Frame& F, const float* AA, const float* UU, const float* CA, const float* CH, const bf16_t* GG, bf16_t* HG, const float* h0s  , float* out, int j) {
    constexpr int NPI = BATCH * 32 * 2, NSI = DECB * 2;
    for (int it = F.vcu; it < NPI + NSI; it += F.G) {
        if (it < NPI) { const int bc = it >> 1, c = (it & 1) * 512 + F.tid; const int b = bc >> 5, ch = bc & 31;
            float h = 0.f;
#pragma unroll
            for (int k0 = 0; k0 < 32; k0 += 16) { float ca[16], chh[16];
#pragma unroll
                for (int k = 0; k < 16; ++k) { const bool on = (k0 + k) < ch; ca[k] = on ? CA[(size_t)(b * 32 + k0 + k) * D + c] : 1.f; chh[k] = on ? CH[(size_t)(b * 32 + k0 + k) * D + c] : 0.f; }
#pragma unroll
                for (int k = 0; k < 16; ++k) h = ca[k] * h + chh[k]; }
            const size_t r0 = (size_t)b * SEQ + ch * 64;
#pragma unroll
            for (int t0 = 0; t0 < 64; t0 += 16) { float at[16], ut[16]; bf16_t gv[16];
#pragma unroll
                for (int t = 0; t < 16; ++t) { at[t] = AA[(r0 + t0 + t) * D + c]; ut[t] = UU[(r0 + t0 + t) * D + c]; gv[t] = GG[(r0 + t0 + t) * D + c]; }
#pragma unroll
                for (int t = 0; t < 16; ++t) { h = at[t] * h + ut[t]; HG[(r0 + t0 + t) * D + c] = (bf16_t)f2bf(h * bf2f(gv[t])); } }
            if (ch == 31) out[O_HP + (size_t)(j * BATCH + b) * D + c] = h; }
        else { const int q = it - NPI, b = q >> 1, c = (q & 1) * 512 + F.tid; float h = h0s[(size_t)b * D + c];
#pragma unroll
            for (int s = 0; s < 4; ++s) { const size_t r = (size_t)MP + b * 4 + s; h = AA[r * D + c] * h + UU[r * D + c]; HG[r * D + c] = (bf16_t)f2bf(h * bf2f(GG[r * D + c])); }
            out[O_HS + (size_t)(j * DECB + b) * D + c] = h; }
    }
}

namespace att {
__device__ __forceinline__ int crow(int r, int hi) { return (r & 3) + 8 * (r >> 2) + 4 * hi; }
__device__ __forceinline__ int koff(int key, int c16) { return key * 128 + ((c16 ^ ((key >> 1) & 7)) << 4); }
__device__ __forceinline__ int voff8(int key, int c8) { return key * 128 + ((c8 ^ (((key >> 1) & 1) << 3)) << 3); }
__device__ __forceinline__ float pmax(float v) { auto rr = __builtin_amdgcn_permlane32_swap(__float_as_uint(v), __float_as_uint(v), false, false); return fmaxf(__uint_as_float(rr[0]), __uint_as_float(rr[1])); }
__device__ __forceinline__ float psum(float v) { auto rr = __builtin_amdgcn_permlane32_swap(__float_as_uint(v), __float_as_uint(v), false, false); return __uint_as_float(rr[0]) + __uint_as_float(rr[1]); }
__device__ __forceinline__ float pother(float v, int hi) { auto rr = __builtin_amdgcn_permlane32_swap(__float_as_uint(v), __float_as_uint(v), false, false); return hi ? __uint_as_float(rr[0]) : __uint_as_float(rr[1]); }
typedef short v4i16_t __attribute__((ext_vector_type(4)));
__device__ __forceinline__ s16x4 vtr(const LAS unsigned char* p) { return __builtin_bit_cast(s16x4, __builtin_amdgcn_ds_read_tr16_b64_v4i16((LAS v4i16_t*)p)); }

__device__ __forceinline__ f32x16 s_tile(const LAS unsigned char* Kt, int key0, const bf16x8 (&qf)[4], int lane) {
    const int kq = lane & 31, hi = lane >> 5; f32x16 s = {0};
#pragma unroll
    for (int ks = 0; ks < 4; ++ks) { const bf16x8 kf = *(const LAS bf16x8*)(Kt + koff(key0 + kq, 2 * ks + hi)); s = __builtin_amdgcn_mfma_f32_32x32x16_bf16(kf, qf[ks], s, 0, 0, 0); }
    return s;
}
__device__ __forceinline__ void pv_tile(const LAS unsigned char* Vt, int key0, const f32x16& p, f32x16 (&o)[2], int lane) {
    const int hi = lane >> 5, gI = (lane >> 4) & 1, l15 = lane & 15, qp = l15 >> 2, pp = l15 & 3;
    unsigned pk[8];
#pragma unroll
    for (int i = 0; i < 8; ++i) pk[i] = pk2(p[2 * i], p[2 * i + 1]);
#pragma unroll
    for (int st = 0; st < 2; ++st) { const u32x4 pw = {pk[4 * st], pk[4 * st + 1], pk[4 * st + 2], pk[4 * st + 3]}; const bf16x8 pb = __builtin_bit_cast(bf16x8, pw);
#pragma unroll
        for (int dt = 0; dt < 2; ++dt) { const int c8 = 8 * dt + 4 * gI + pp, k1 = key0 + 16 * st + 4 * hi + qp;
            const s16x4 lo = vtr(Vt + voff8(k1, c8)), h4 = vtr(Vt + voff8(k1 + 8, c8));
            const bf16x8 vf = {lo[0], lo[1], lo[2], lo[3], h4[0], h4[1], h4[2], h4[3]};
            o[dt] = __builtin_amdgcn_mfma_f32_32x32x16_bf16(vf, pb, o[dt], 0, 0, 0); } }
}
template <class VF>
__device__ __forceinline__ void flash32(const LAS unsigned char* Kt, const LAS unsigned char* Vt, int key0, const bf16x8 (&qf)[4], float& m, float& l, f32x16 (&o)[2], int lane, VF valid) {
    f32x16 s = s_tile(Kt, key0, qf, lane); const int hi = lane >> 5;
    float tm = -1e30f;
#pragma unroll
    for (int r = 0; r < 16; ++r) { const bool v = valid(crow(r, hi)); s[r] = v ? s[r] : -1e30f; tm = fmaxf(tm, s[r]); }
    tm = pmax(tm);
    const float mn = fmaxf(m, tm), f = ex2(m - mn); m = mn;
    float ps = 0.f;
#pragma unroll
    for (int r = 0; r < 16; ++r) { const float p = s[r] > -1e29f ? ex2(s[r] - mn) : 0.f; s[r] = p; ps += p; }
    l = l * f + ps;
#pragma unroll
    for (int r = 0; r < 16; ++r) { o[0][r] *= f; o[1][r] *= f; }
    pv_tile(Vt, key0, s, o, lane);
}

constexpr int P_KT0 = 0, P_VT0 = 8192, P_KT1 = 16384, P_VT1 = 24576, P_KC = 32768, P_VC = 49152, P_IMP = 65536, P_IMPS = 98304, P_SELM = 102400;

__device__ __forceinline__ void stage_kv64(LAS unsigned char* Kt, LAS unsigned char* Vt, const u32x4& rk, const u32x4& rv, int tid) {
    const int key = tid >> 3, c16 = tid & 7;
    *(LAS u32x4*)(Kt + koff(key, c16)) = rk; *(LAS u32x4*)(Vt + key * 128 + ((c16 ^ (((key >> 1) & 1) << 2)) << 4)) = rv;
}

__device__ __forceinline__ void nsa_prompt_item(LAS unsigned char* lds, int b, int qblk, int g, const bf16_t* QB, const bf16_t* KV6, const bf16_t* KCP, const float* G32, bf16_t* OB, int tid_in) {
    int tid_ = tid_in; asm volatile("" : "+v"(tid_));
    const int tid = tid_, lane = tid & 63, w = __builtin_amdgcn_readfirstlane(tid >> 6), q = lane & 31, hi = lane >> 5;
    const int t0 = 32 * qblk, t = t0 + q, cur = qblk >> 1, head = 8 * g + w; const size_t m = (size_t)b * SEQ + t;
#pragma unroll
    for (int i = 0; i < 2; ++i) { const int idx = tid + 512 * i, key = idx >> 3, c16 = idx & 7;
        const u32x4 kk = *(const u32x4*)(KCP + ((size_t)((0 * 16 + b * 2 + g) * 128 + key)) * 64 + c16 * 8), vv = *(const u32x4*)(KCP + ((size_t)((1 * 16 + b * 2 + g) * 128 + key)) * 64 + c16 * 8);
        *(LAS u32x4*)(lds + P_KC + koff(key, c16)) = kk; *(LAS u32x4*)(lds + P_VC + key * 128 + ((c16 ^ (((key >> 1) & 1) << 2)) << 4)) = vv; }
    bf16x8 qf[4];
#pragma unroll
    for (int ks = 0; ks < 4; ++ks) qf[ks] = *(const bf16x8*)(QB + m * 1024 + head * 64 + 16 * ks + 8 * hi);
    const float g0 = G32[m * 48 + g * 24 + w * 3 + 0], g1 = G32[m * 48 + g * 24 + w * 3 + 1], g2 = G32[m * 48 + g * 24 + w * 3 + 2];
    __syncthreads();
    f32x16 otot[2];
    {
        f32x16 s[4]; float mx = -1e30f;
#pragma unroll
        for (int tl = 0; tl < 4; ++tl) { s[tl] = s_tile(lds + P_KC, 32 * tl, qf, lane);
#pragma unroll
            for (int r = 0; r < 16; ++r) { const int c = 32 * tl + crow(r, hi); const bool v = (16 * c + 31 <= t); s[tl][r] = v ? s[tl][r] : -1e30f; mx = fmaxf(mx, s[tl][r]); } }
        mx = pmax(mx); float sum = 0.f;
#pragma unroll
        for (int tl = 0; tl < 4; ++tl)
#pragma unroll
            for (int r = 0; r < 16; ++r) { const float e = s[tl][r] > -1e29f ? ex2(s[tl][r] - mx) : 0.f; s[tl][r] = e; sum += e; }
        sum = psum(sum); const float inv = 1.f / fmaxf(sum, 1e-30f);
        float G[16], lastv[16];
#pragma unroll
        for (int tl = 0; tl < 4; ++tl)
#pragma unroll
            for (int k = 0; k < 4; ++k) { float a = 0.f;
#pragma unroll
                for (int i = 0; i < 4; ++i) { s[tl][4 * k + i] *= inv; a += s[tl][4 * k + i]; }
                G[4 * tl + k] = a; lastv[4 * tl + k] = s[tl][4 * k + 3]; }
        float oth[16];
#pragma unroll
        for (int i = 0; i < 16; ++i) oth[i] = pother(lastv[i], hi);
        LAS float* imp = (LAS float*)(lds + P_IMP) + (w * 32 + q) * 32;
#pragma unroll
        for (int i = 0; i < 16; ++i) { const int tl = i >> 2, k = i & 3; const int n = 2 * k + hi + 8 * tl;
            const float prev = hi ? oth[i] : (i ? oth[i - 1] : 0.f); imp[n] = G[i] + prev; }
        f32x16 oc[2] = {{0}, {0}};
#pragma unroll
        for (int tl = 0; tl < 4; ++tl) pv_tile(lds + P_VC, 32 * tl, s[tl], oc, lane);
        otot[0] = oc[0] * g0; otot[1] = oc[1] * g0;
    }
    __syncthreads();
    {
        const int qq = lane >> 4, n2 = lane & 15, qs = 4 * w + qq;
        LAS float* imps = (LAS float*)(lds + P_IMPS) + qs * 32; float val[2];
#pragma unroll
        for (int e = 0; e < 2; ++e) { const int n = n2 + 16 * e; float v = 0.f;
#pragma unroll
            for (int ww = 0; ww < 8; ++ww) v += ((LAS float*)(lds + P_IMP))[(ww * 32 + qs) * 32 + n];
            if (n == 0 || n == cur || n == cur - 1) v = 1e6f;
            if (n > cur) v = -1.f;
            val[e] = v; imps[n] = v; }
        LDS_WAIT(); asm volatile("" ::: "memory");
        int rank0 = 0, rank1 = 0;
        for (int np = 0; np < 32; ++np) { const float vp = imps[np];
            rank0 += (vp > val[0] || (vp == val[0] && np < n2)) ? 1 : 0; rank1 += (vp > val[1] || (vp == val[1] && np < n2 + 16)) ? 1 : 0; }
        const unsigned long long b0 = __ballot(rank0 < 16), b1 = __ballot(rank1 < 16);
        const unsigned mask = (unsigned)((b0 >> (16 * qq)) & 0xffffull) | ((unsigned)((b1 >> (16 * qq)) & 0xffffull) << 16);
        if (n2 == 0) ((LAS unsigned*)(lds + P_SELM))[qs] = mask;
    }
    __syncthreads();
    const unsigned mymask = ((LAS unsigned*)(lds + P_SELM))[q];
    unsigned um = mymask;
#pragma unroll
    for (int o = 1; o < 32; o <<= 1) um |= (unsigned)__shfl_xor((int)um, o);
    um = (unsigned)__builtin_amdgcn_readfirstlane((int)um);
    const bf16_t* Ksel = KV6 + ((size_t)((2 * 8 + b) * 2 + g) * 2048) * 64; const bf16_t* Vsel = KV6 + ((size_t)((3 * 8 + b) * 2 + g) * 2048) * 64;
    const bf16_t* Kwin = KV6 + ((size_t)((4 * 8 + b) * 2 + g) * 2048) * 64; const bf16_t* Vwin = KV6 + ((size_t)((5 * 8 + b) * 2 + g) * 2048) * 64;
    const int ldoff = (tid >> 3) * 64 + (tid & 7) * 8;
    {
        unsigned rem = um & (cur == 31 ? 0xffffffffu : ((1u << (cur + 1)) - 1u));
        float mm = -1e30f, ll = 0.f; f32x16 o[2] = {{0}, {0}};
        int n = __builtin_ctz(rem); rem &= rem - 1;
        u32x4 rk = *(const u32x4*)(Ksel + (size_t)n * 4096 + ldoff), rv = *(const u32x4*)(Vsel + (size_t)n * 4096 + ldoff);
        int buf = 0;
        for (;;) {
            LAS unsigned char* Kt = lds + (buf ? P_KT1 : P_KT0); LAS unsigned char* Vt = lds + (buf ? P_VT1 : P_VT0);
            stage_kv64(Kt, Vt, rk, rv, tid);
            __syncthreads();
            const int nn = rem ? __builtin_ctz(rem) : -1;
            if (nn >= 0) { rem &= rem - 1; rk = *(const u32x4*)(Ksel + (size_t)nn * 4096 + ldoff); rv = *(const u32x4*)(Vsel + (size_t)nn * 4096 + ldoff); }
            const bool selq = (mymask >> n) & 1u;
#pragma unroll
            for (int hf = 0; hf < 2; ++hf) { const int kb = 64 * n + 32 * hf;
                flash32(Kt, Vt, 32 * hf, qf, mm, ll, o, lane, [&](int kk) { return selq && (kb + kk <= t); }); }
            if (nn < 0) break;
            n = nn; buf ^= 1;
        }
        ll = psum(ll); const float sc = g1 / fmaxf(ll, 1e-30f);
        otot[0] += o[0] * sc; otot[1] += o[1] * sc;
    }
    __syncthreads();
    {
        const int nlo = cur - 8 < 0 ? 0 : cur - 8;
        float mm = -1e30f, ll = 0.f; f32x16 o[2] = {{0}, {0}};
        u32x4 rk = *(const u32x4*)(Kwin + (size_t)nlo * 4096 + ldoff), rv = *(const u32x4*)(Vwin + (size_t)nlo * 4096 + ldoff);
        int buf = 0;
        for (int n = nlo; n <= cur; ++n) {
            LAS unsigned char* Kt = lds + (buf ? P_KT1 : P_KT0); LAS unsigned char* Vt = lds + (buf ? P_VT1 : P_VT0);
            stage_kv64(Kt, Vt, rk, rv, tid);
            __syncthreads();
            if (n < cur) { rk = *(const u32x4*)(Kwin + (size_t)(n + 1) * 4096 + ldoff); rv = *(const u32x4*)(Vwin + (size_t)(n + 1) * 4096 + ldoff); }
#pragma unroll
            for (int hf = 0; hf < 2; ++hf) { const int kb = 64 * n + 32 * hf;
                flash32(Kt, Vt, 32 * hf, qf, mm, ll, o, lane, [&](int kk) { const int key = kb + kk; return key <= t && key >= t - 512; }); }
            buf ^= 1;
        }
        ll = psum(ll); const float sc = g2 / fmaxf(ll, 1e-30f);
        otot[0] += o[0] * sc; otot[1] += o[1] * sc;
    }
    bf16_t* op = OB + m * 1024 + head * 64;
#pragma unroll
    for (int dt = 0; dt < 2; ++dt)
#pragma unroll
        for (int k4 = 0; k4 < 4; ++k4) { u32x2 wv; wv.x = pk2(otot[dt][4 * k4], otot[dt][4 * k4 + 1]); wv.y = pk2(otot[dt][4 * k4 + 2], otot[dt][4 * k4 + 3]);
            *(u32x2*)(op + 32 * dt + 8 * k4 + 4 * hi) = wv; }
    __syncthreads();
}

constexpr int S_TILE = 0  , S_OBUF = 0  , S_KC = 65536, S_VC = 81920, S_PBUF = 98304  ,
              S_MST = 114688  , S_LST = 115712, S_IMPS = 116736  , S_SELF = 117376  ;

__device__ __forceinline__ void s_write_partial(LAS unsigned char* lds, int w, int lane, float mm, float ll, const f32x16 (&o)[2]) {
    const int j = lane & 31, hi = lane >> 5;
    if (hi == 0) { ((LAS float*)(lds + S_MST))[w * 32 + j] = mm; ((LAS float*)(lds + S_LST))[w * 32 + j] = ll; }
    LAS float* ob = (LAS float*)(lds + S_OBUF) + w * 2048;
#pragma unroll
    for (int dt = 0; dt < 2; ++dt)
#pragma unroll
        for (int r = 0; r < 16; ++r) ob[(32 * dt + crow(r, hi)) * 32 + j] = o[dt][r];
}
__device__ __forceinline__ void s_merge(LAS unsigned char* lds, int nw, int tid, float gate, float (&acc)[4]) {
    const int j = tid & 31; const LAS float* ms = (const LAS float*)(lds + S_MST); const LAS float* ls = (const LAS float*)(lds + S_LST);
    float M = -1e30f;
    for (int w = 0; w < nw; ++w) M = fmaxf(M, ms[w * 32 + j]);
    float L = 0.f, wt[8];
    for (int w = 0; w < 8; ++w) { wt[w] = (w < nw) ? ex2(ms[w * 32 + j] - M) : 0.f; if (w < nw) L += ls[w * 32 + j] * wt[w]; }
    const float sc = gate / fmaxf(L, 1e-30f);
#pragma unroll
    for (int i = 0; i < 4; ++i) { const int d = (tid >> 5) + 16 * i; float v = 0.f;
        for (int w = 0; w < nw; ++w) v += ((const LAS float*)(lds + S_OBUF))[w * 2048 + d * 32 + j] * wt[w];
        acc[i] += v * sc; }
}
__device__ __forceinline__ void s_load_half_f32(LAS unsigned char* Kt, LAS unsigned char* Vt, const float* ksrc, const float* vsrc, size_t rstride, int nvalid, int lane) {
    const int kr = lane >> 4, c = lane & 15;
#pragma unroll
    for (int i = 0; i < 8; ++i) { const int key = 4 * i + kr; f32x4 kv = {0.f, 0.f, 0.f, 0.f}, vv = {0.f, 0.f, 0.f, 0.f};
        if (key < nvalid) { kv = *(const f32x4*)(ksrc + (size_t)key * rstride + 4 * c); vv = *(const f32x4*)(vsrc + (size_t)key * rstride + 4 * c); }
        u32x2 kw; kw.x = pk2(kv[0], kv[1]); kw.y = pk2(kv[2], kv[3]); u32x2 vw; vw.x = pk2(vv[0], vv[1]); vw.y = pk2(vv[2], vv[3]);
        *(LAS u32x2*)(Kt + koff(key, c >> 1) + 8 * (c & 1)) = kw; *(LAS u32x2*)(Vt + voff8(key, c)) = vw; }
}
__device__ __forceinline__ void s_load_rows_bf16(LAS unsigned char* Kt, LAS unsigned char* Vt, int key0, const bf16_t* ksrc, const bf16_t* vsrc, size_t rstride, int nvalid, int lane) {
    const int kr = lane >> 4, c = lane & 15;
    for (int i = 0; i < 8; ++i) { const int kk = 4 * i + kr; if (kk >= nvalid) break;
        const u32x2 kw = *(const u32x2*)(ksrc + (size_t)kk * rstride + 4 * c), vw = *(const u32x2*)(vsrc + (size_t)kk * rstride + 4 * c);
        *(LAS u32x2*)(Kt + koff(key0 + kk, c >> 1) + 8 * (c & 1)) = kw; *(LAS u32x2*)(Vt + voff8(key0 + kk, c)) = vw; }
}

__device__ __forceinline__ void nsa_sample_item(LAS unsigned char* lds, int b, int g, int layer, const bf16_t* QB, const bf16_t* KVS, const bf16_t* KCS, const float* G32,
                                                const float* ckv, const float* cwin, const int* pt, bf16_t* OB, int tid_in) {
    int tid_ = tid_in; asm volatile("" : "+v"(tid_));
    const int tid = tid_, lane = tid & 63, w = __builtin_amdgcn_readfirstlane(tid >> 6), j = lane & 31, hi = lane >> 5, qy = j >> 3, hh = j & 7;
    const size_t ms = (size_t)MP + 4 * b + qy; const int head = 8 * g + hh;
#pragma unroll
    for (int i = 0; i < 2; ++i) { const int idx = tid + 512 * i, key = idx >> 3, c16 = idx & 7;
        const u32x4 kk = *(const u32x4*)(KCS + ((size_t)((((layer * 2 + 0) * DECB + b) * 2 + g) * 128 + key)) * 64 + c16 * 8), vv = *(const u32x4*)(KCS + ((size_t)((((layer * 2 + 1) * DECB + b) * 2 + g) * 128 + key)) * 64 + c16 * 8);
        *(LAS u32x4*)(lds + S_KC + koff(key, c16)) = kk; *(LAS u32x4*)(lds + S_VC + key * 128 + ((c16 ^ (((key >> 1) & 1) << 2)) << 4)) = vv; }
    bf16x8 qf[4];
#pragma unroll
    for (int ks = 0; ks < 4; ++ks) qf[ks] = *(const bf16x8*)(QB + ms * 1024 + head * 64 + 16 * ks + 8 * hi);
    const float g0 = G32[ms * 48 + g * 24 + hh * 3 + 0], g1 = G32[ms * 48 + g * 24 + hh * 3 + 1], g2 = G32[ms * 48 + g * 24 + hh * 3 + 2];
    float acc[4] = {0.f, 0.f, 0.f, 0.f};
    if (tid < 8) ((LAS unsigned*)(lds + S_SELF))[tid] = 0u;
    __syncthreads();
    if (w < 4) {
        f32x16 s = s_tile(lds + S_KC, 32 * w, qf, lane); float mx = -1e30f;
#pragma unroll
        for (int r = 0; r < 16; ++r) { const int c = 32 * w + crow(r, hi); s[r] = (c < 127) ? s[r] : -1e30f; mx = fmaxf(mx, s[r]); }
        mx = pmax(mx); float sum = 0.f;
#pragma unroll
        for (int r = 0; r < 16; ++r) { const float e = s[r] > -1e29f ? ex2(s[r] - mx) : 0.f; s[r] = e; sum += e; ((LAS float*)(lds + S_PBUF))[(32 * w + crow(r, hi)) * 32 + j] = e; }
        sum = psum(sum);
        f32x16 o[2] = {{0}, {0}}; pv_tile(lds + S_VC, 32 * w, s, o, lane);
        s_write_partial(lds, w, lane, mx, sum, o);
    }
    __syncthreads();
    s_merge(lds, 4, tid, g0, acc);
    if (tid < 132) { const int q4 = tid / 33, n = tid % 33; float v = 0.f;
        const LAS float* msb = (const LAS float*)(lds + S_MST); const LAS float* lsb = (const LAS float*)(lds + S_LST);
        for (int h8 = 0; h8 < 8; ++h8) { const int jj = 8 * q4 + h8; float M = -1e30f;
            for (int ww = 0; ww < 4; ++ww) M = fmaxf(M, msb[ww * 32 + jj]);
            float L = 0.f; for (int ww = 0; ww < 4; ++ww) L += lsb[ww * 32 + jj] * ex2(msb[ww * 32 + jj] - M);
            float a = 0.f;
            for (int c = 4 * n - 1; c <= 4 * n + 3; ++c) if (c >= 0 && c < 127) a += ((const LAS float*)(lds + S_PBUF))[c * 32 + jj] * ex2(msb[(c >> 5) * 32 + jj] - M);
            v += a / fmaxf(L, 1e-30f); }
        if (n == 0 || n == 32 || n == 31) v = 1e6f;
        ((LAS float*)(lds + S_IMPS))[q4 * 33 + n] = v; }
    __syncthreads();
    if (tid < 132) { const int q4 = tid / 33, n = tid % 33; const float v = ((const LAS float*)(lds + S_IMPS))[q4 * 33 + n]; int rank = 0;
        for (int np = 0; np < 33; ++np) { const float vp = ((const LAS float*)(lds + S_IMPS))[q4 * 33 + np]; rank += (vp > v || (vp == v && np < n)) ? 1 : 0; }
        if (rank < 16) __hip_atomic_fetch_or((LAS unsigned*)(lds + S_SELF) + q4 * 2 + (n >> 5), 1u << (n & 31), __ATOMIC_RELAXED, __HIP_MEMORY_SCOPE_WORKGROUP); }
    __syncthreads();
    unsigned long long mymask, um;
    { const LAS unsigned* sf = (const LAS unsigned*)(lds + S_SELF);
      mymask = (unsigned long long)sf[qy * 2] | ((unsigned long long)sf[qy * 2 + 1] << 32);
      um = (unsigned long long)(sf[0] | sf[2] | sf[4] | sf[6]) | ((unsigned long long)(sf[1] | sf[3] | sf[5] | sf[7]) << 32); }
    LAS unsigned char* Kt = lds + S_TILE + w * 8192; LAS unsigned char* Vt = Kt + 4096;
    {
        float mm = -1e30f, ll = 0.f; f32x16 o[2] = {{0}, {0}}; int idx = 0;
        for (int n = 0; n < 33; ++n) { if (!((um >> n) & 1ull)) continue;
            for (int hf = 0; hf < 2; ++hf) { if (n == 32 && hf == 1) break;
                if ((idx++ & 7) != w) continue;
                if (n < 32) { const int page = pt[b * NPAGES + (n >> 1)]; const float* base = ckv + ((size_t)(layer * NPOOL + page) * PAGE + (n & 1) * 64 + 32 * hf) * 512 + g * 64;
                    s_load_half_f32(Kt, Vt, base + 2 * 128, base + 3 * 128, 512, 32, lane); }
                else { s_load_half_f32(Kt, Vt, nullptr, nullptr, 0, 0, lane); LDS_WAIT();
                    s_load_rows_bf16(Kt, Vt, 0, KVS + (size_t)(4 * b) * 768 + 2 * 128 + g * 64, KVS + (size_t)(4 * b) * 768 + 3 * 128 + g * 64, 768, 4, lane); }
                LDS_WAIT(); asm volatile("" ::: "memory");
                const bool selq = (mymask >> n) & 1ull; const int pos0 = 64 * n + 32 * hf;
                flash32(Kt, Vt, 0, qf, mm, ll, o, lane, [&](int kk) { return selq && (pos0 + kk <= PAST + qy); });
                LDS_WAIT(); asm volatile("" ::: "memory"); } }
        ll = psum(ll);
        __syncthreads();
        s_write_partial(lds, w, lane, mm, ll, o);
        __syncthreads();
        s_merge(lds, 8, tid, g1, acc);
        __syncthreads();
    }
    {
        float mm = -1e30f, ll = 0.f; f32x16 o[2] = {{0}, {0}};
        for (int ht = w; ht < 17; ht += 8) {
            if (ht < 16) { const float* base = cwin + ((size_t)(layer * DECB + b) * 512 + 32 * ht) * 256 + g * 64; s_load_half_f32(Kt, Vt, base, base + 128, 256, 32, lane); }
            else { s_load_half_f32(Kt, Vt, nullptr, nullptr, 0, 0, lane); LDS_WAIT();
                s_load_rows_bf16(Kt, Vt, 0, KVS + (size_t)(4 * b) * 768 + 4 * 128 + g * 64, KVS + (size_t)(4 * b) * 768 + 5 * 128 + g * 64, 768, 4, lane); }
            LDS_WAIT(); asm volatile("" ::: "memory");
            const int i0 = 32 * ht;
            flash32(Kt, Vt, 0, qf, mm, ll, o, lane, [&](int kk) { const int ix = i0 + kk; return ix >= qy && ix <= 512 + qy; });
            LDS_WAIT(); asm volatile("" ::: "memory"); }
        ll = psum(ll);
        __syncthreads();
        s_write_partial(lds, w, lane, mm, ll, o);
        __syncthreads();
        s_merge(lds, 8, tid, g2, acc);
    }
    { const int jj = tid & 31; const size_t mr = (size_t)MP + 4 * b + (jj >> 3); const int hd = 8 * g + (jj & 7);
#pragma unroll
      for (int i = 0; i < 4; ++i) { const int d = (tid >> 5) + 16 * i; OB[mr * 1024 + hd * 64 + d] = (bf16_t)f2bf(acc[i]); } }
    __syncthreads();
}
}

constexpr int N_PHASES = 4 + 4 * 12;
__global__ void __launch_bounds__(NWAVES * 64, 2) mega_fwd(Args args) {
    extern __shared__ __attribute__((aligned(16))) unsigned char lds_raw[];
    Frame F;
    const int wave0 = __builtin_amdgcn_readfirstlane((int)threadIdx.x >> 6);
    F.lds = (LAS unsigned char*)lds_raw; F.tid = make_tid(wave0); F.lane = F.tid & 63; F.wave = wave0;
    F.G = gridDim.x; { const int bx0 = blockIdx.x; F.vcu = (F.G % 8 == 0) ? (bx0 % 8) * (F.G / 8) + bx0 / 8 : bx0; }
    F.ws = args.ws; F.out = args.out;
    unsigned char* ws0 = args.ws; float* out0 = args.out; int layer0 = 0;
#define PH_LOCALS unsigned char* ws = ws0; asm volatile("" : "+s"(ws)); float* outl = out0; asm volatile("" : "+s"(outl)); int layer = layer0; asm volatile("" : "+s"(layer)); const int j = layer >> 1; (void)j; int bx = (int)blockIdx.x; asm volatile("" : "+s"(bx)); (void)bx; F.ws = ws; F.out = outl; { const int G_ = F.G; F.vcu = (G_ % 8 == 0) ? (bx % 8) * (G_ / 8) + bx / 8 : bx; } { const int t_ = make_tid(wave0); F.tid = t_; F.lane = t_ & 63; F.wave = __builtin_amdgcn_readfirstlane(t_ >> 6); }
    for (int u = F.tid; u < (LDS_BYTES - LDSCTL_OFF) / 4; u += NWAVES * 64) ((LAS unsigned*)(F.lds + LDSCTL_OFF))[u] = 0u;
    __syncthreads();
    const int lo = args.ph_lo, hi = args.ph_hi;
    XcdBarrier bar = xcd_barrier_post((unsigned*)(ws0 + WS_CTL) + CW_BAR, (volatile LAS unsigned*)(F.lds + MISC_OFF) + 8, F.tid);
    int ph = 0;
#define IN_PH() (lo <= ph && ph < hi)
#ifndef ONLY_SITE
#define SITE(k) true
#else
#define SITE(k) ((k) == ONLY_SITE)
#endif
#define REPS(k) ((((unsigned long long)(PROBE_MASK)) >> (k)) & 1ull ? 2 : 1)
#define END_PH() do { if (lo <= ph && ph + 1 < hi) xcd_barrier(bar, make_tid(wave0)); ++ph; } while (0)

#ifndef SKIP_P0
    if (IN_PH() && SITE(1)) for (int rep_ = 0; rep_ < REPS(1); ++rep_) { PH_LOCALS; p0_prologue(F); }
#endif
    END_PH();
    if (IN_PH() && SITE(2)) for (int rep_ = 0; rep_ < REPS(2); ++rep_) { PH_LOCALS;
        { pg8::Gemm g{(const bf16_t*)(ws + WS_PB), (const bf16_t*)(ws + WS_W_PROJ), DPLE, DPLE, DPLE}; pg8::Sched S; S.init(4 * MT / 256, 4, F.G, bx, DPLE, DPLE);
          S.b_pm_mul = pg8::Sched::rmul(MT / 256); S.b_pm_bytes = (long)1024 * DPLE * 2;
          pg8::EpiBf16G<false> E{(bf16_t*)(ws + WS_PP), D, nullptr, 0};
          pg8::gemm_phase(F.lds, g, S, E, F.tid); }
    }
    END_PH();
    if (IN_PH() && SITE(21)) for (int rep_ = 0; rep_ < REPS(21); ++rep_) { PH_LOCALS;
        load_b1p(F);
        { pg8::Gemm g{(const bf16_t*)(ws + WS_CS), (const bf16_t*)(ws + WS_W_CMP1), 1024, 2048, 2048}; pg8::Sched S; S.init(512, 1, F.G, bx, 1024, 2048);
          S.b_pm_mul = pg8::Sched::rmul(128); S.b_pm_bytes = (long)256 * 2048 * 2;
          pg8::EpiBf16G<true> E{(bf16_t*)(ws + WS_HIDS), 256, (const LAS float*)(F.lds + LDS_B1P_OFF), 7};
          pg8::gemm_phase(F.lds, g, S, E, F.tid); }
    }
    END_PH();
    if (IN_PH() && SITE(3)) for (int rep_ = 0; rep_ < REPS(3); ++rep_) { PH_LOCALS; cmp_stage2(F, (const bf16_t*)(ws + WS_HIDS), (const bf16_t*)(ws + WS_W_CMP2), 32768, 131072, (bf16_t*)(ws + WS_KCS)); }
    END_PH();

    for (layer0 = 0; layer0 < DEPTH; ++layer0) {
        if ((layer0 & 1) == 0) {
            if (IN_PH() && SITE(4)) for (int rep_ = 0; rep_ < REPS(4); ++rep_) { PH_LOCALS;
                pg8::Gemm g{(const bf16_t*)(ws + WS_XB), (const bf16_t*)(ws + WS_W_NSA_IN) + (size_t)j * NSA_NP * 1024, D, D, D}; pg8::Sched S; S.init(MT / 256, NSA_NP / 256, F.G, bx, D, D);
                pg8::EpiNsaIn E{(bf16_t*)(ws + WS_QB), (bf16_t*)(ws + WS_KV6), (bf16_t*)(ws + WS_KVS), (float*)(ws + WS_G32), F.out, j};
                pg8::gemm_phase(F.lds, g, S, E, F.tid);
            }
            END_PH();
            if (IN_PH() && SITE(5)) for (int rep_ = 0; rep_ < REPS(5); ++rep_) { PH_LOCALS;
                load_b1p(F);
                pg8::Gemm g{(const bf16_t*)(ws + WS_KV6), (const bf16_t*)(ws + WS_W_CMP1) + (size_t)j * 2 * 256 * 2048, 1024, 2048, 2048}; pg8::Sched S; S.init(16, 1, F.G, bx, 1024, 2048);
                S.b_pm_mul = pg8::Sched::rmul(8); S.b_pm_bytes = (long)256 * 2048 * 2;
                pg8::EpiBf16G<true> E{(bf16_t*)(ws + WS_HIDP), 256, (const LAS float*)(F.lds + LDS_B1P_OFF) + j * 512, 3};
                pg8::gemm_phase(F.lds, g, S, E, F.tid);
            }
            END_PH();
            if (IN_PH() && SITE(6)) for (int rep_ = 0; rep_ < REPS(6); ++rep_) { PH_LOCALS; cmp_stage2(F, (const bf16_t*)(ws + WS_HIDP), (const bf16_t*)(ws + WS_W_CMP2) + (size_t)j * 2 * 64 * 256, 2048, 4096, (bf16_t*)(ws + WS_KCP)); }
            END_PH();
            if (IN_PH() && SITE(7)) for (int rep_ = 0; rep_ < REPS(7); ++rep_) { PH_LOCALS;
                for (int it = F.vcu; it < 1024; it += F.G) { const int k = it >> 8, a16 = (it >> 4) & 15, bg = it & 15;
                    const int qblk = k == 0 ? 63 - a16 : k == 1 ? 32 + a16 : k == 2 ? 31 - a16 : a16;
                    att::nsa_prompt_item(F.lds, bg >> 1, qblk, bg & 1, (const bf16_t*)(ws + WS_QB), (const bf16_t*)(ws + WS_KV6), (const bf16_t*)(ws + WS_KCP), (const float*)(ws + WS_G32), (bf16_t*)(ws + WS_OB), F.tid); }
            }
            END_PH();
            if (IN_PH() && SITE(22)) for (int rep_ = 0; rep_ < REPS(22); ++rep_) { PH_LOCALS;
                for (int q = F.vcu; q < 256; q += F.G)
                    att::nsa_sample_item(F.lds, q >> 1, q & 1, j, (const bf16_t*)(ws + WS_QB), (const bf16_t*)(ws + WS_KVS), (const bf16_t*)(ws + WS_KCS), (const float*)(ws + WS_G32),
                                         (const float*)in_ptr(2), (const float*)in_ptr(3), (const int*)in_ptr(7), (bf16_t*)(ws + WS_OB), F.tid);
            }
            END_PH();
            if (IN_PH() && SITE(8)) for (int rep_ = 0; rep_ < REPS(8); ++rep_) { PH_LOCALS;
                pg8::Gemm g{(const bf16_t*)(ws + WS_OB), (const bf16_t*)(ws + WS_W_NSA_OUT) + (size_t)j * D * D, D, D, D}; pg8::Sched S; S.init(MT / 256, 4, F.G, bx, D, D);
                pg8::EpiResid E{(const float*)(ws + WS_X32), (float*)(ws + WS_PRE)};
                pg8::gemm_phase(F.lds, g, S, E, F.tid);
            }
            END_PH();
        } else {
            if (IN_PH() && SITE(9)) for (int rep_ = 0; rep_ < REPS(9); ++rep_) { PH_LOCALS;
                pg8::Gemm g{(const bf16_t*)(ws + WS_XB), (const bf16_t*)(ws + WS_W_RG_IN) + (size_t)j * 2048 * D, D, D, D}; pg8::Sched S; S.init(MT / 256, 8, F.G, bx, D, D);
                pg8::EpiRgIn E{(bf16_t*)(ws + WS_GG), (bf16_t*)(ws + WS_RECB), F.out, j};
                pg8::gemm_phase(F.lds, g, S, E, F.tid);
            }
            END_PH();
            if (IN_PH() && SITE(10)) for (int rep_ = 0; rep_ < REPS(10); ++rep_) { PH_LOCALS; rg_conv_phase(F, (const bf16_t*)(ws + WS_RECB), (const float*)in_ptr(17) + (size_t)j * 4 * D, (const float*)in_ptr(18) + (size_t)j * D,
                                         (const float*)in_ptr(5) + (size_t)j * DECB * 3 * D, (bf16_t*)(ws + WS_REC)); }
            END_PH();
            if (IN_PH() && SITE(11)) for (int rep_ = 0; rep_ < REPS(11); ++rep_) { PH_LOCALS;
                pg8::Gemm g{(const bf16_t*)(ws + WS_REC), (const bf16_t*)(ws + WS_W_RG_G) + (size_t)j * 8 * 256 * 256, D, 256, 256}; pg8::Sched S; S.init(MT / 256, 8, F.G, bx, D, 256);
                S.a_pn_mul = pg8::Sched::rmul(2); S.a_pn_bytes = 256 * 2;
                pg8::EpiRgGate E{(const bf16_t*)(ws + WS_REC), (const float*)in_ptr(20) + (size_t)j * D, (const float*)in_ptr(22) + (size_t)j * D, (const float*)(ws + WS_SPT) + (size_t)j * D, (float*)(ws + WS_AA), (float*)(ws + WS_UU)};
                pg8::gemm_phase(F.lds, g, S, E, F.tid);
            }
            END_PH();
            if (IN_PH() && SITE(12)) for (int rep_ = 0; rep_ < REPS(12); ++rep_) { PH_LOCALS; scan1_phase(F, (const float*)(ws + WS_AA), (const float*)(ws + WS_UU), (float*)(ws + WS_CA), (float*)(ws + WS_CH)); }
            END_PH();
            if (IN_PH() && SITE(13)) for (int rep_ = 0; rep_ < REPS(13); ++rep_) { PH_LOCALS; scan2_phase(F, (const float*)(ws + WS_AA), (const float*)(ws + WS_UU), (const float*)(ws + WS_CA), (const float*)(ws + WS_CH), (const bf16_t*)(ws + WS_GG), (bf16_t*)(ws + WS_HG),
                                       (const float*)in_ptr(4) + (size_t)j * DECB * D, F.out, j); }
            END_PH();
            if (IN_PH() && SITE(14)) for (int rep_ = 0; rep_ < REPS(14); ++rep_) { PH_LOCALS;
                pg8::Gemm g{(const bf16_t*)(ws + WS_HG), (const bf16_t*)(ws + WS_W_RG_OUT) + (size_t)j * D * D, D, D, D}; pg8::Sched S; S.init(MT / 256, 4, F.G, bx, D, D);
                pg8::EpiResid E{(const float*)(ws + WS_X32), (float*)(ws + WS_PRE)};
                pg8::gemm_phase(F.lds, g, S, E, F.tid);
            }
            END_PH();
        }
        if (IN_PH() && SITE(15)) for (int rep_ = 0; rep_ < REPS(15); ++rep_) { PH_LOCALS; ln_phase(F, (const float*)(ws + WS_PRE), (const float*)in_ptr(29) + (size_t)layer * D, (const float*)in_ptr(30) + (size_t)layer * D, (float*)(ws + WS_H32), (bf16_t*)(ws + WS_HB)); }
        END_PH();
        if (IN_PH() && SITE(16)) for (int rep_ = 0; rep_ < REPS(16); ++rep_) { PH_LOCALS;
            pg8::Gemm g{(const bf16_t*)(ws + WS_HB), (const bf16_t*)(ws + WS_W_UP) + (size_t)layer * 6144 * D, D, D, D}; pg8::Sched S; S.init(MT / 256, 24, F.G, bx, D, D);
            pg8::EpiUp E{(bf16_t*)(ws + WS_U), F.out, layer};
            pg8::gemm_phase(F.lds, g, S, E, F.tid);
        }
        END_PH();
        if (IN_PH() && SITE(17)) for (int rep_ = 0; rep_ < REPS(17); ++rep_) { PH_LOCALS; ffn_conv_phase(F, (const bf16_t*)(ws + WS_U), (const float*)in_ptr(26) + (size_t)layer * 3 * 6144, (const float*)in_ptr(27) + (size_t)layer * 6144,
                                      (const float*)in_ptr(6) + (size_t)layer * DECB * 2 * 6144, (bf16_t*)(ws + WS_ACT)); }
        END_PH();
        if (IN_PH() && SITE(18)) for (int rep_ = 0; rep_ < REPS(18); ++rep_) { PH_LOCALS;
            pg8::Gemm g{(const bf16_t*)(ws + WS_ACT), (const bf16_t*)(ws + WS_W_DOWN) + (size_t)layer * D * DFF, DFF, DFF, DFF}; pg8::Sched S; S.init(MT / 256, 4, F.G, bx, DFF, DFF);
            pg8::EpiResid E{(const float*)(ws + WS_H32), (float*)(ws + WS_PRE)};
            pg8::gemm_phase(F.lds, g, S, E, F.tid);
        }
        END_PH();
        if (IN_PH() && SITE(19)) for (int rep_ = 0; rep_ < REPS(19); ++rep_) { PH_LOCALS; ln_phase(F, (const float*)(ws + WS_PRE), (const float*)in_ptr(31) + (size_t)layer * D, (const float*)in_ptr(32) + (size_t)layer * D, (float*)(ws + WS_H32), (bf16_t*)(ws + WS_HB)); }
        END_PH();
        if (IN_PH() && SITE(20)) for (int rep_ = 0; rep_ < REPS(20); ++rep_) { PH_LOCALS;
            pg8::Gemm g{(const bf16_t*)(ws + WS_HB), (const bf16_t*)(ws + WS_W_GATE) + (size_t)layer * D * D, D, D, D}; pg8::Sched S; S.init(MT / 256, 4, F.G, bx, D, D);
            pg8::EpiPle E{(const float*)(ws + WS_H32), (const bf16_t*)(ws + WS_PP) + (size_t)layer * MT * D, (float*)(ws + WS_X32), (bf16_t*)(ws + WS_XB), F.out, layer == DEPTH - 1 ? 1 : 0};
            pg8::gemm_phase(F.lds, g, S, E, F.tid);
        }
        END_PH();
    }
}

extern "C" void kernel_launch(void* const* d_in, const int* in_sizes, int n_in, void* d_out, int out_size, void* d_ws, size_t ws_size, hipStream_t stream) {
    static int grid = 0;
    if (grid == 0) {
        if (n_in != 35 || (size_t)out_size != O_END || ws_size < WS_END) { fprintf(stderr, "kernel_launch: unexpected problem (n_in %d, out %d, ws %zu need %zu)\n", n_in, out_size, ws_size, (size_t)WS_END); grid = -1; return; }
        int dev = 0, cus = 0, per_cu = 0;
        if (hipGetDevice(&dev) != hipSuccess || hipDeviceGetAttribute(&cus, hipDeviceAttributeMultiprocessorCount, dev) != hipSuccess) { grid = -1; return; }
        if (hipFuncSetAttribute((const void*)mega_fwd, hipFuncAttributeMaxDynamicSharedMemorySize, LDS_BYTES) != hipSuccess) { fprintf(stderr, "kernel_launch: hipFuncSetAttribute failed\n"); grid = -1; return; }
        if (hipOccupancyMaxActiveBlocksPerMultiprocessor(&per_cu, (const void*)mega_fwd, NWAVES * 64, LDS_BYTES) != hipSuccess || per_cu < 1)
            fprintf(stderr, "kernel_launch: occupancy query reports %d blocks per CU\n", per_cu);
        (void)hipGetLastError();
        grid = cus;
    }
    if (grid < 0) return;
    hipMemsetAsync((char*)d_ws + WS_CTL, 0, CTL_ZERO_BYTES, stream);
    Args a{};
    for (int i = 0; i < 35; ++i) a.in[i] = d_in[i];
    a.out = (float*)d_out; a.ws = (unsigned char*)d_ws;
#if MK_ONE_LAUNCH
    a.ph_lo = 0; a.ph_hi = N_PHASES;
    hipLaunchKernelGGL(mega_fwd, dim3(grid), dim3(NWAVES * 64), LDS_BYTES, stream, a);
#else
    for (int p = 0; p < N_PHASES; ++p) { a.ph_lo = p; a.ph_hi = p + 1; hipLaunchKernelGGL(mega_fwd, dim3(grid), dim3(NWAVES * 64), LDS_BYTES, stream, a); }
#endif
}
```

Baseline: 5.003 ms.

## Split decode rows out of prompt GEMMs into dedicated split-K skinny GEMM path

Each GEMM phase now runs the large prompt part (MP rows) through the existing 256-row tiled GEMM. The 512 decode rows go through a new split-K skinny MFMA GEMM that reduces partial sums across 8 waves in LDS, with epilogues fused into lambdas. This avoids padding decode rows into 256-row tiles that straddle the prompt/decode boundary. It also moves the RG-LRU gate nonlinearity for decode rows into the scan phase and puts PLE inputs/outputs in separate decode buffers. The risks are extra phase work, lower MFMA efficiency per skinny task, and more epilogue code.

```diff
diff --git a/kernel.hip b/kernel.hip
--- a/kernel.hip
+++ b/kernel.hip
@@ -61,7 +61,9 @@
 constexpr size_t WS_X32 = WS_B1PART + 1 * MiB;
 constexpr size_t WS_XB = WS_X32 + 66 * MiB;
 constexpr size_t WS_PB = WS_XB + 33 * MiB;
+constexpr size_t WS_PBS = WS_PB + 32 * MiB;
 constexpr size_t WS_PP = WS_PB + 33 * MiB;
+constexpr size_t WS_PPS = WS_PP + 128 * MiB;
 constexpr size_t WS_CS = WS_PP + 132 * MiB;
 constexpr size_t WS_HIDS = WS_CS + 257 * MiB;
 constexpr size_t WS_KCS = WS_HIDS + 64 * MiB;
@@ -377,6 +379,37 @@
     }
 };
 }
+
+
+template <class EF>
+__device__ __forceinline__ void sgemm(LAS unsigned char* lds, int tid_in, int vcu, int G, const bf16_t* A, int lda, int nrt, const bf16_t* Bt, int ldb, int K, int nct, EF ef) {
+    int tid_ = tid_in; asm volatile("" : "+v"(tid_));
+    const int tid = tid_, lane = tid & 63, w = __builtin_amdgcn_readfirstlane(tid >> 6), r32 = lane & 31, hi = lane >> 5;
+    LAS float* part = (LAS float*)lds;
+    const int kw = K >> 3, nsteps = kw >> 4;
+    for (int task = vcu; task < nrt * nct; task += G) { const int rt = task % nrt, ct = task / nrt;
+        const bf16_t* ap = A + (size_t)(32 * rt + r32) * lda + w * kw + 8 * hi;
+        const bf16_t* bp = Bt + (size_t)(64 * ct + r32) * ldb + w * kw + 8 * hi;
+        f32x16 acc0 = {0}, acc1 = {0};
+        for (int s0 = 0; s0 < nsteps; s0 += 8) { bf16x8 af[8], b0[8], b1[8];
+#pragma unroll
+            for (int i = 0; i < 8; ++i) if (s0 + i < nsteps) { af[i] = *(const bf16x8*)(ap + 16 * (s0 + i)); b0[i] = *(const bf16x8*)(bp + 16 * (s0 + i)); b1[i] = *(const bf16x8*)(bp + (size_t)32 * ldb + 16 * (s0 + i)); }
+#pragma unroll
+            for (int i = 0; i < 8; ++i) if (s0 + i < nsteps) { acc0 = __builtin_amdgcn_mfma_f32_32x32x16_bf16(b0[i], af[i], acc0, 0, 0, 0); acc1 = __builtin_amdgcn_mfma_f32_32x32x16_bf16(b1[i], af[i], acc1, 0, 0, 0); } }
+        LAS float* pr = part + (w * 32 + r32) * 64;
+#pragma unroll
+        for (int k4 = 0; k4 < 4; ++k4) {
+            *(LAS f32x4*)(pr + (((2 * k4 + hi) ^ (r32 & 15)) << 2)) = (f32x4){acc0[4 * k4], acc0[4 * k4 + 1], acc0[4 * k4 + 2], acc0[4 * k4 + 3]};
+            *(LAS f32x4*)(pr + (((8 + 2 * k4 + hi) ^ (r32 & 15)) << 2)) = (f32x4){acc1[4 * k4], acc1[4 * k4 + 1], acc1[4 * k4 + 2], acc1[4 * k4 + 3]}; }
+        __syncthreads();
+        { const int row = tid >> 4, c16 = tid & 15; f32x4 v = {0.f, 0.f, 0.f, 0.f};
+#pragma unroll
+          for (int ww = 0; ww < 8; ++ww) v += *(const LAS f32x4*)(part + (ww * 32 + row) * 64 + ((c16 ^ (row & 15)) << 2));
+          ef(32 * rt + row, 64 * ct + 4 * c16, v); }
+        __syncthreads();
+    }
+}
+__device__ __forceinline__ u32x2 pack4(const f32x4& v) { u32x2 w; w.x = pk2(v[0], v[1]); w.y = pk2(v[2], v[3]); return w; }
 
 #define XB_TMO      128
 #define XB_XCNT(j)  (256  + 64 * (j))
@@ -517,7 +550,7 @@
             const float* src = (m < MP) ? (const float*)in_ptr(8) + ((size_t)i * MP + m) * DPLE : (const float*)in_ptr(9) + ((size_t)i * MS + (m - MP)) * DPLE;
             v[r] = *((const f32x4*)src + lane); }
 #pragma unroll
-        for (int r = 0; r < 8; ++r) { u32x2 w; w.x = pk2(v[r][0], v[r][1]); w.y = pk2(v[r][2], v[r][3]); *((u32x2*)((bf16_t*)(ws + WS_PB) + (size_t)(r0 + r) * DPLE) + lane) = w; }
+        for (int r = 0; r < 8; ++r) { u32x2 w; w.x = pk2(v[r][0], v[r][1]); w.y = pk2(v[r][2], v[r][3]); const int rr = r0 + r, i = rr / MT, m = rr % MT; bf16_t* dst = (m < MP) ? (bf16_t*)(ws + WS_PB) + ((size_t)i * MP + m) * DPLE : (bf16_t*)(ws + WS_PBS) + ((size_t)i * MS + (m - MP)) * DPLE; *((u32x2*)dst + lane) = w; }
     }
     { const int* pt = (const int*)in_ptr(7); const float* ckv = (const float*)in_ptr(2); bf16_t* cs = (bf16_t*)(ws + WS_CS);
       const int kv = lane >> 5, gg = (lane >> 4) & 1, c4 = lane & 15;
@@ -678,7 +711,8 @@
             for (int t = 0; t < 16; ++t) { h = at[t] * h + ut[t]; a *= at[t]; } }
         CA[(size_t)bc * D + c] = a; CH[(size_t)bc * D + c] = h; }
 }
-__device__ __forceinline__ void scan2_phase(Frame& F, const float* AA, const float* UU, const float* CA, const float* CH, const bf16_t* GG, bf16_t* HG, const float* h0s  , float* out, int j) {
+__device__ __forceinline__ void scan2_phase(Frame& F, const float* AA, const float* UU, const float* CA, const float* CH, const bf16_t* GG, bf16_t* HG, const float* h0s  ,
+                                            const bf16_t* REC, const float* ga_b, const float* gx_b, const float* spt, float* out, int j) {
     constexpr int NPI = BATCH * 32 * 2, NSI = DECB * 2;
     for (int it = F.vcu; it < NPI + NSI; it += F.G) {
         if (it < NPI) { const int bc = it >> 1, c = (it & 1) * 512 + F.tid; const int b = bc >> 5, ch = bc & 31;
@@ -698,8 +732,12 @@
                 for (int t = 0; t < 16; ++t) { h = at[t] * h + ut[t]; HG[(r0 + t0 + t) * D + c] = (bf16_t)f2bf(h * bf2f(gv[t])); } }
             if (ch == 31) out[O_HP + (size_t)(j * BATCH + b) * D + c] = h; }
         else { const int q = it - NPI, b = q >> 1, c = (q & 1) * 512 + F.tid; float h = h0s[(size_t)b * D + c];
-#pragma unroll
-            for (int s = 0; s < 4; ++s) { const size_t r = (size_t)MP + b * 4 + s; h = AA[r * D + c] * h + UU[r * D + c]; HG[r * D + c] = (bf16_t)f2bf(h * bf2f(GG[r * D + c])); }
+            const float gab = ga_b[c], gxb = gx_b[c], sp = spt[c]; constexpr float L2E = 1.4426950408889634f;
+#pragma unroll
+            for (int s = 0; s < 4; ++s) { const size_t r = (size_t)MP + b * 4 + s;
+                const float rg = __builtin_amdgcn_rcpf(1.f + ex2(-L2E * (AA[r * D + c] + gab))), ig = __builtin_amdgcn_rcpf(1.f + ex2(-L2E * (UU[r * D + c] + gxb)));
+                const float t = sp * rg, a = ex2(t), a2 = ex2(2.f * t), u = __builtin_amdgcn_sqrtf(fmaxf(1.f - a2, 0.f)) * ig * bf2f(REC[r * D + c]);
+                h = a * h + u; HG[r * D + c] = (bf16_t)f2bf(h * bf2f(GG[r * D + c])); }
             out[O_HS + (size_t)(j * DECB + b) * D + c] = h; }
     }
 }
@@ -1041,10 +1079,13 @@
 #endif
     END_PH();
     if (IN_PH() && SITE(2)) for (int rep_ = 0; rep_ < REPS(2); ++rep_) { PH_LOCALS;
-        { pg8::Gemm g{(const bf16_t*)(ws + WS_PB), (const bf16_t*)(ws + WS_W_PROJ), DPLE, DPLE, DPLE}; pg8::Sched S; S.init(4 * MT / 256, 4, F.G, bx, DPLE, DPLE);
-          S.b_pm_mul = pg8::Sched::rmul(MT / 256); S.b_pm_bytes = (long)1024 * DPLE * 2;
+        { pg8::Gemm g{(const bf16_t*)(ws + WS_PB), (const bf16_t*)(ws + WS_W_PROJ), DPLE, DPLE, DPLE}; pg8::Sched S; S.init(4 * MP / 256, 4, F.G, bx, DPLE, DPLE);
+          S.b_pm_mul = pg8::Sched::rmul(MP / 256); S.b_pm_bytes = (long)1024 * DPLE * 2;
           pg8::EpiBf16G<false> E{(bf16_t*)(ws + WS_PP), D, nullptr, 0};
           pg8::gemm_phase(F.lds, g, S, E, F.tid); }
+        for (int i = 0; i < DEPTH; ++i) { bf16_t* pps = (bf16_t*)(ws + WS_PPS) + (size_t)i * MS * D;
+            sgemm(F.lds, F.tid, F.vcu, F.G, (const bf16_t*)(ws + WS_PBS) + (size_t)i * MS * DPLE, DPLE, MS / 32, (const bf16_t*)(ws + WS_W_PROJ) + (size_t)i * D * DPLE, DPLE, DPLE, D / 64,
+                  [&](int sr, int col, f32x4 v) { *(u32x2*)(pps + (size_t)sr * D + col) = pack4(v); }); }
     }
     END_PH();
     if (IN_PH() && SITE(21)) for (int rep_ = 0; rep_ < REPS(21); ++rep_) { PH_LOCALS;
@@ -1061,17 +1102,24 @@
     for (layer0 = 0; layer0 < DEPTH; ++layer0) {
         if ((layer0 & 1) == 0) {
             if (IN_PH() && SITE(4)) for (int rep_ = 0; rep_ < REPS(4); ++rep_) { PH_LOCALS;
-                pg8::Gemm g{(const bf16_t*)(ws + WS_XB), (const bf16_t*)(ws + WS_W_NSA_IN) + (size_t)j * NSA_NP * 1024, D, D, D}; pg8::Sched S; S.init(MT / 256, NSA_NP / 256, F.G, bx, D, D);
-                pg8::EpiNsaIn E{(bf16_t*)(ws + WS_QB), (bf16_t*)(ws + WS_KV6), (bf16_t*)(ws + WS_KVS), (float*)(ws + WS_G32), F.out, j};
-                pg8::gemm_phase(F.lds, g, S, E, F.tid);
+                { pg8::Gemm g{(const bf16_t*)(ws + WS_XB), (const bf16_t*)(ws + WS_W_NSA_IN) + (size_t)j * NSA_NP * 1024, D, D, D}; pg8::Sched S; S.init(MP / 256, NSA_NP / 256, F.G, bx, D, D);
+                  pg8::EpiNsaIn E{(bf16_t*)(ws + WS_QB), (bf16_t*)(ws + WS_KV6), (bf16_t*)(ws + WS_KVS), (float*)(ws + WS_G32), F.out, j};
+                  pg8::gemm_phase(F.lds, g, S, E, F.tid); }
+                { bf16_t* QB = (bf16_t*)(ws + WS_QB); bf16_t* KVS = (bf16_t*)(ws + WS_KVS); float* G32 = (float*)(ws + WS_G32); float* out = F.out;
+                  sgemm(F.lds, F.tid, F.vcu, F.G, (const bf16_t*)(ws + WS_XB) + (size_t)MP * D, D, MS / 32, (const bf16_t*)(ws + WS_W_NSA_IN) + (size_t)j * NSA_NP * 1024, D, D, 29,
+                    [&](int sr, int col, f32x4 v) {
+                        if (col < 1024) { *(u32x2*)(QB + (size_t)(MP + sr) * 1024 + col) = pack4(v * QSCALE); }
+                        else if (col < 1792) { const int kc = col - 1024; *(u32x2*)(KVS + (size_t)sr * 768 + kc) = pack4(v);
+                            if (kc < 512) *(f32x4*)(out + O_KVS + (size_t)(j * MS + sr) * 512 + kc) = v;
+                            else *(f32x4*)(out + O_WINS + ((size_t)(j * DECB + (sr >> 2)) * 512 + 508 + (sr & 3)) * 256 + (kc - 512)) = v; }
+                        else if (col < 1840) { f32x4 s4; for (int e = 0; e < 4; ++e) s4[e] = sigm(v[e]); *(f32x4*)(G32 + (size_t)(MP + sr) * 48 + (col - 1792)) = s4; } }); }
             }
             END_PH();
             if (IN_PH() && SITE(5)) for (int rep_ = 0; rep_ < REPS(5); ++rep_) { PH_LOCALS;
                 load_b1p(F);
-                pg8::Gemm g{(const bf16_t*)(ws + WS_KV6), (const bf16_t*)(ws + WS_W_CMP1) + (size_t)j * 2 * 256 * 2048, 1024, 2048, 2048}; pg8::Sched S; S.init(16, 1, F.G, bx, 1024, 2048);
-                S.b_pm_mul = pg8::Sched::rmul(8); S.b_pm_bytes = (long)256 * 2048 * 2;
-                pg8::EpiBf16G<true> E{(bf16_t*)(ws + WS_HIDP), 256, (const LAS float*)(F.lds + LDS_B1P_OFF) + j * 512, 3};
-                pg8::gemm_phase(F.lds, g, S, E, F.tid);
+                for (int kv = 0; kv < 2; ++kv) { const LAS float* bt = (const LAS float*)(F.lds + LDS_B1P_OFF) + (j * 2 + kv) * 256; bf16_t* hid = (bf16_t*)(ws + WS_HIDP) + (size_t)kv * 2048 * 256;
+                    sgemm(F.lds, F.tid, F.vcu, F.G, (const bf16_t*)(ws + WS_KV6) + (size_t)kv * 16 * 2048 * 64, 1024, 64, (const bf16_t*)(ws + WS_W_CMP1) + (size_t)(j * 2 + kv) * 256 * 2048, 2048, 2048, 4,
+                        [&](int r, int col, f32x4 v) { f32x4 o; for (int e = 0; e < 4; ++e) o[e] = gelu_t(v[e] + bt[col + e]); *(u32x2*)(hid + (size_t)r * 256 + col) = pack4(o); }); }
             }
             END_PH();
             if (IN_PH() && SITE(6)) for (int rep_ = 0; rep_ < REPS(6); ++rep_) { PH_LOCALS; cmp_stage2(F, (const bf16_t*)(ws + WS_HIDP), (const bf16_t*)(ws + WS_W_CMP2) + (size_t)j * 2 * 64 * 256, 2048, 4096, (bf16_t*)(ws + WS_KCP)); }
@@ -1089,63 +1137,91 @@
             }
             END_PH();
             if (IN_PH() && SITE(8)) for (int rep_ = 0; rep_ < REPS(8); ++rep_) { PH_LOCALS;
-                pg8::Gemm g{(const bf16_t*)(ws + WS_OB), (const bf16_t*)(ws + WS_W_NSA_OUT) + (size_t)j * D * D, D, D, D}; pg8::Sched S; S.init(MT / 256, 4, F.G, bx, D, D);
-                pg8::EpiResid E{(const float*)(ws + WS_X32), (float*)(ws + WS_PRE)};
-                pg8::gemm_phase(F.lds, g, S, E, F.tid);
+                { pg8::Gemm g{(const bf16_t*)(ws + WS_OB), (const bf16_t*)(ws + WS_W_NSA_OUT) + (size_t)j * D * D, D, D, D}; pg8::Sched S; S.init(MP / 256, 4, F.G, bx, D, D);
+                  pg8::EpiResid E{(const float*)(ws + WS_X32), (float*)(ws + WS_PRE)};
+                  pg8::gemm_phase(F.lds, g, S, E, F.tid); }
+                { const float* xs = (const float*)(ws + WS_X32) + (size_t)MP * D; float* pre = (float*)(ws + WS_PRE) + (size_t)MP * D;
+                  sgemm(F.lds, F.tid, F.vcu, F.G, (const bf16_t*)(ws + WS_OB) + (size_t)MP * D, D, MS / 32, (const bf16_t*)(ws + WS_W_NSA_OUT) + (size_t)j * D * D, D, D, D / 64,
+                    [&](int sr, int col, f32x4 v) { const size_t o = (size_t)sr * D + col; *(f32x4*)(pre + o) = *(const f32x4*)(xs + o) * ALPHA + v; }); }
             }
             END_PH();
         } else {
             if (IN_PH() && SITE(9)) for (int rep_ = 0; rep_ < REPS(9); ++rep_) { PH_LOCALS;
-                pg8::Gemm g{(const bf16_t*)(ws + WS_XB), (const bf16_t*)(ws + WS_W_RG_IN) + (size_t)j * 2048 * D, D, D, D}; pg8::Sched S; S.init(MT / 256, 8, F.G, bx, D, D);
-                pg8::EpiRgIn E{(bf16_t*)(ws + WS_GG), (bf16_t*)(ws + WS_RECB), F.out, j};
-                pg8::gemm_phase(F.lds, g, S, E, F.tid);
+                { pg8::Gemm g{(const bf16_t*)(ws + WS_XB), (const bf16_t*)(ws + WS_W_RG_IN) + (size_t)j * 2048 * D, D, D, D}; pg8::Sched S; S.init(MP / 256, 8, F.G, bx, D, D);
+                  pg8::EpiRgIn E{(bf16_t*)(ws + WS_GG), (bf16_t*)(ws + WS_RECB), F.out, j};
+                  pg8::gemm_phase(F.lds, g, S, E, F.tid); }
+                { bf16_t* GG = (bf16_t*)(ws + WS_GG) + (size_t)MP * D; bf16_t* RECB = (bf16_t*)(ws + WS_RECB) + (size_t)MP * D; float* out = F.out;
+                  sgemm(F.lds, F.tid, F.vcu, F.G, (const bf16_t*)(ws + WS_XB) + (size_t)MP * D, D, MS / 32, (const bf16_t*)(ws + WS_W_RG_IN) + (size_t)j * 2048 * D, D, D, 32,
+                    [&](int sr, int col, f32x4 v) {
+                        if (col < 1024) { f32x4 o; for (int e = 0; e < 4; ++e) o[e] = gelu_t(v[e]); *(u32x2*)(GG + (size_t)sr * D + col) = pack4(o); }
+                        else { const int c = col - 1024; *(u32x2*)(RECB + (size_t)sr * D + c) = pack4(v);
+                            if ((sr & 3) >= 1) *(f32x4*)(out + O_RCS + ((size_t)(j * DECB + (sr >> 2)) * 3 + ((sr & 3) - 1)) * D + c) = v; } }); }
             }
             END_PH();
             if (IN_PH() && SITE(10)) for (int rep_ = 0; rep_ < REPS(10); ++rep_) { PH_LOCALS; rg_conv_phase(F, (const bf16_t*)(ws + WS_RECB), (const float*)in_ptr(17) + (size_t)j * 4 * D, (const float*)in_ptr(18) + (size_t)j * D,
                                          (const float*)in_ptr(5) + (size_t)j * DECB * 3 * D, (bf16_t*)(ws + WS_REC)); }
             END_PH();
             if (IN_PH() && SITE(11)) for (int rep_ = 0; rep_ < REPS(11); ++rep_) { PH_LOCALS;
-                pg8::Gemm g{(const bf16_t*)(ws + WS_REC), (const bf16_t*)(ws + WS_W_RG_G) + (size_t)j * 8 * 256 * 256, D, 256, 256}; pg8::Sched S; S.init(MT / 256, 8, F.G, bx, D, 256);
-                S.a_pn_mul = pg8::Sched::rmul(2); S.a_pn_bytes = 256 * 2;
-                pg8::EpiRgGate E{(const bf16_t*)(ws + WS_REC), (const float*)in_ptr(20) + (size_t)j * D, (const float*)in_ptr(22) + (size_t)j * D, (const float*)(ws + WS_SPT) + (size_t)j * D, (float*)(ws + WS_AA), (float*)(ws + WS_UU)};
-                pg8::gemm_phase(F.lds, g, S, E, F.tid);
+                { pg8::Gemm g{(const bf16_t*)(ws + WS_REC), (const bf16_t*)(ws + WS_W_RG_G) + (size_t)j * 8 * 256 * 256, D, 256, 256}; pg8::Sched S; S.init(MP / 256, 8, F.G, bx, D, 256);
+                  S.a_pn_mul = pg8::Sched::rmul(2); S.a_pn_bytes = 256 * 2;
+                  pg8::EpiRgGate E{(const bf16_t*)(ws + WS_REC), (const float*)in_ptr(20) + (size_t)j * D, (const float*)in_ptr(22) + (size_t)j * D, (const float*)(ws + WS_SPT) + (size_t)j * D, (float*)(ws + WS_AA), (float*)(ws + WS_UU)};
+                  pg8::gemm_phase(F.lds, g, S, E, F.tid); }
+                for (int nb = 0; nb < 4; ++nb) { float* AAs = (float*)(ws + WS_AA) + (size_t)MP * D + nb * 256; float* UUs = (float*)(ws + WS_UU) + (size_t)MP * D + nb * 256;
+                    sgemm(F.lds, F.tid, F.vcu, F.G, (const bf16_t*)(ws + WS_REC) + (size_t)MP * D + nb * 256, D, MS / 32, (const bf16_t*)(ws + WS_W_RG_G) + ((size_t)j * 8 + nb * 2) * 256 * 256, 256, 256, 8,
+                        [&](int sr, int col, f32x4 v) { const int ch = (col >> 8) * 128 + (col & 127); *(f32x4*)(((col >> 7) & 1 ? UUs : AAs) + (size_t)sr * D + ch) = v; }); }
             }
             END_PH();
             if (IN_PH() && SITE(12)) for (int rep_ = 0; rep_ < REPS(12); ++rep_) { PH_LOCALS; scan1_phase(F, (const float*)(ws + WS_AA), (const float*)(ws + WS_UU), (float*)(ws + WS_CA), (float*)(ws + WS_CH)); }
             END_PH();
             if (IN_PH() && SITE(13)) for (int rep_ = 0; rep_ < REPS(13); ++rep_) { PH_LOCALS; scan2_phase(F, (const float*)(ws + WS_AA), (const float*)(ws + WS_UU), (const float*)(ws + WS_CA), (const float*)(ws + WS_CH), (const bf16_t*)(ws + WS_GG), (bf16_t*)(ws + WS_HG),
-                                       (const float*)in_ptr(4) + (size_t)j * DECB * D, F.out, j); }
+                                       (const float*)in_ptr(4) + (size_t)j * DECB * D, (const bf16_t*)(ws + WS_REC), (const float*)in_ptr(20) + (size_t)j * D, (const float*)in_ptr(22) + (size_t)j * D, (const float*)(ws + WS_SPT) + (size_t)j * D, F.out, j); }
             END_PH();
             if (IN_PH() && SITE(14)) for (int rep_ = 0; rep_ < REPS(14); ++rep_) { PH_LOCALS;
-                pg8::Gemm g{(const bf16_t*)(ws + WS_HG), (const bf16_t*)(ws + WS_W_RG_OUT) + (size_t)j * D * D, D, D, D}; pg8::Sched S; S.init(MT / 256, 4, F.G, bx, D, D);
-                pg8::EpiResid E{(const float*)(ws + WS_X32), (float*)(ws + WS_PRE)};
-                pg8::gemm_phase(F.lds, g, S, E, F.tid);
+                { pg8::Gemm g{(const bf16_t*)(ws + WS_HG), (const bf16_t*)(ws + WS_W_RG_OUT) + (size_t)j * D * D, D, D, D}; pg8::Sched S; S.init(MP / 256, 4, F.G, bx, D, D);
+                  pg8::EpiResid E{(const float*)(ws + WS_X32), (float*)(ws + WS_PRE)};
+                  pg8::gemm_phase(F.lds, g, S, E, F.tid); }
+                { const float* xs = (const float*)(ws + WS_X32) + (size_t)MP * D; float* pre = (float*)(ws + WS_PRE) + (size_t)MP * D;
+                  sgemm(F.lds, F.tid, F.vcu, F.G, (const bf16_t*)(ws + WS_HG) + (size_t)MP * D, D, MS / 32, (const bf16_t*)(ws + WS_W_RG_OUT) + (size_t)j * D * D, D, D, D / 64,
+                    [&](int sr, int col, f32x4 v) { const size_t o = (size_t)sr * D + col; *(f32x4*)(pre + o) = *(const f32x4*)(xs + o) * ALPHA + v; }); }
             }
             END_PH();
         }
         if (IN_PH() && SITE(15)) for (int rep_ = 0; rep_ < REPS(15); ++rep_) { PH_LOCALS; ln_phase(F, (const float*)(ws + WS_PRE), (const float*)in_ptr(29) + (size_t)layer * D, (const float*)in_ptr(30) + (size_t)layer * D, (float*)(ws + WS_H32), (bf16_t*)(ws + WS_HB)); }
         END_PH();
         if (IN_PH() && SITE(16)) for (int rep_ = 0; rep_ < REPS(16); ++rep_) { PH_LOCALS;
-            pg8::Gemm g{(const bf16_t*)(ws + WS_HB), (const bf16_t*)(ws + WS_W_UP) + (size_t)layer * 6144 * D, D, D, D}; pg8::Sched S; S.init(MT / 256, 24, F.G, bx, D, D);
-            pg8::EpiUp E{(bf16_t*)(ws + WS_U), F.out, layer};
-            pg8::gemm_phase(F.lds, g, S, E, F.tid);
+            { pg8::Gemm g{(const bf16_t*)(ws + WS_HB), (const bf16_t*)(ws + WS_W_UP) + (size_t)layer * 6144 * D, D, D, D}; pg8::Sched S; S.init(MP / 256, 24, F.G, bx, D, D);
+              pg8::EpiUp E{(bf16_t*)(ws + WS_U), F.out, layer};
+              pg8::gemm_phase(F.lds, g, S, E, F.tid); }
+            { bf16_t* U = (bf16_t*)(ws + WS_U) + (size_t)MP * 6144; float* out = F.out;
+              sgemm(F.lds, F.tid, F.vcu, F.G, (const bf16_t*)(ws + WS_HB) + (size_t)MP * D, D, MS / 32, (const bf16_t*)(ws + WS_W_UP) + (size_t)layer * 6144 * D, D, D, 96,
+                [&](int sr, int col, f32x4 v) { const int nat = ((col >> 7) & 1) * DFF + (col >> 8) * 128 + (col & 127); *(u32x2*)(U + (size_t)sr * 6144 + nat) = pack4(v);
+                    if ((sr & 3) >= 2) *(f32x4*)(out + O_FCS + ((size_t)(layer * DECB + (sr >> 2)) * 2 + ((sr & 3) - 2)) * 6144 + nat) = v; }); }
         }
         END_PH();
         if (IN_PH() && SITE(17)) for (int rep_ = 0; rep_ < REPS(17); ++rep_) { PH_LOCALS; ffn_conv_phase(F, (const bf16_t*)(ws + WS_U), (const float*)in_ptr(26) + (size_t)layer * 3 * 6144, (const float*)in_ptr(27) + (size_t)layer * 6144,
                                       (const float*)in_ptr(6) + (size_t)layer * DECB * 2 * 6144, (bf16_t*)(ws + WS_ACT)); }
         END_PH();
         if (IN_PH() && SITE(18)) for (int rep_ = 0; rep_ < REPS(18); ++rep_) { PH_LOCALS;
-            pg8::Gemm g{(const bf16_t*)(ws + WS_ACT), (const bf16_t*)(ws + WS_W_DOWN) + (size_t)layer * D * DFF, DFF, DFF, DFF}; pg8::Sched S; S.init(MT / 256, 4, F.G, bx, DFF, DFF);
-            pg8::EpiResid E{(const float*)(ws + WS_H32), (float*)(ws + WS_PRE)};
-            pg8::gemm_phase(F.lds, g, S, E, F.tid);
+            { pg8::Gemm g{(const bf16_t*)(ws + WS_ACT), (const bf16_t*)(ws + WS_W_DOWN) + (size_t)layer * D * DFF, DFF, DFF, DFF}; pg8::Sched S; S.init(MP / 256, 4, F.G, bx, DFF, DFF);
+              pg8::EpiResid E{(const float*)(ws + WS_H32), (float*)(ws + WS_PRE)};
+              pg8::gemm_phase(F.lds, g, S, E, F.tid); }
+            { const float* hs = (const float*)(ws + WS_H32) + (size_t)MP * D; float* pre = (float*)(ws + WS_PRE) + (size_t)MP * D;
+              sgemm(F.lds, F.tid, F.vcu, F.G, (const bf16_t*)(ws + WS_ACT) + (size_t)MP * DFF, DFF, MS / 32, (const bf16_t*)(ws + WS_W_DOWN) + (size_t)layer * D * DFF, DFF, DFF, D / 64,
+                [&](int sr, int col, f32x4 v) { const size_t o = (size_t)sr * D + col; *(f32x4*)(pre + o) = *(const f32x4*)(hs + o) * ALPHA + v; }); }
         }
         END_PH();
         if (IN_PH() && SITE(19)) for (int rep_ = 0; rep_ < REPS(19); ++rep_) { PH_LOCALS; ln_phase(F, (const float*)(ws + WS_PRE), (const float*)in_ptr(31) + (size_t)layer * D, (const float*)in_ptr(32) + (size_t)layer * D, (float*)(ws + WS_H32), (bf16_t*)(ws + WS_HB)); }
         END_PH();
         if (IN_PH() && SITE(20)) for (int rep_ = 0; rep_ < REPS(20); ++rep_) { PH_LOCALS;
-            pg8::Gemm g{(const bf16_t*)(ws + WS_HB), (const bf16_t*)(ws + WS_W_GATE) + (size_t)layer * D * D, D, D, D}; pg8::Sched S; S.init(MT / 256, 4, F.G, bx, D, D);
-            pg8::EpiPle E{(const float*)(ws + WS_H32), (const bf16_t*)(ws + WS_PP) + (size_t)layer * MT * D, (float*)(ws + WS_X32), (bf16_t*)(ws + WS_XB), F.out, layer == DEPTH - 1 ? 1 : 0};
-            pg8::gemm_phase(F.lds, g, S, E, F.tid);
+            { pg8::Gemm g{(const bf16_t*)(ws + WS_HB), (const bf16_t*)(ws + WS_W_GATE) + (size_t)layer * D * D, D, D, D}; pg8::Sched S; S.init(MP / 256, 4, F.G, bx, D, D);
+              pg8::EpiPle E{(const float*)(ws + WS_H32), (const bf16_t*)(ws + WS_PP) + (size_t)layer * MP * D, (float*)(ws + WS_X32), (bf16_t*)(ws + WS_XB), F.out, layer == DEPTH - 1 ? 1 : 0};
+              pg8::gemm_phase(F.lds, g, S, E, F.tid); }
+            { const float* hs = (const float*)(ws + WS_H32) + (size_t)MP * D; const bf16_t* pps = (const bf16_t*)(ws + WS_PPS) + (size_t)layer * MS * D;
+              float* xs = (float*)(ws + WS_X32) + (size_t)MP * D; bf16_t* xbs = (bf16_t*)(ws + WS_XB) + (size_t)MP * D; float* out = F.out; const bool last = layer == DEPTH - 1;
+              sgemm(F.lds, F.tid, F.vcu, F.G, (const bf16_t*)(ws + WS_HB) + (size_t)MP * D, D, MS / 32, (const bf16_t*)(ws + WS_W_GATE) + (size_t)layer * D * D, D, D, D / 64,
+                [&](int sr, int col, f32x4 v) { const size_t o = (size_t)sr * D + col; const f32x4 h = *(const f32x4*)(hs + o); const u32x2 pw = *(const u32x2*)(pps + o);
+                    f32x4 r; r[0] = h[0] + sigm(v[0]) * bflo(pw.x); r[1] = h[1] + sigm(v[1]) * bfhi(pw.x); r[2] = h[2] + sigm(v[2]) * bflo(pw.y); r[3] = h[3] + sigm(v[3]) * bfhi(pw.y);
+                    if (last) *(f32x4*)(out + O_YS + o) = r; else { *(f32x4*)(xs + o) = r; *(u32x2*)(xbs + o) = pack4(r); } }); }
         }
         END_PH();
     }
```

After: 4.679 ms. 6.5% less time.
